# Kernel tuning notes

Measured on AMD Instinct MI355X. Metric: run time of the kernel, lower is better.

The kernel has to match this reference:

```python
"""Hybrid post-norm decoder layer stack (DeepNorm residual scaling).

Each layer is ONE mixer sub-layer with three parallel branches fed by the same
residual-stream input x (already LayerNorm-ed by the previous layer's post-norm):
  A) mLSTM matrix memory (xLSTM), chunkwise-parallel with running-max stabiliser
  B) short gated depthwise width-3 causal convolution (LFM2 / Hymba style)
  C) 4-head cross-attention into 256 fixed memory tokens
One combined input projection supplies every branch's q/k/v/gates, a SiLU gate
path per branch and three per-channel sigmoid merge gates. Each branch is
projected to D_MODEL, the branches are merged by their sigmoid gates and summed,
then one output projection; x <- LayerNorm(alpha * x + sublayer(x)).

Inputs:  x (BATCH, SEQ, D_MODEL), mem (BATCH, MEM_LEN, D_MODEL), per-layer params
         stacked on a leading DEPTH axis.
Output:  (BATCH, SEQ, D_MODEL)
"""
import jax, jax.numpy as jnp
from jax import lax
import numpy as np

D_MODEL = 4096
BATCH = 4
SEQ = 2048
DEPTH = 1

MEM_LEN = 256
M_HEADS = 8
M_QK_DIM = 256
M_V_DIM = 512
M_QK = M_HEADS * M_QK_DIM
M_V = M_HEADS * M_V_DIM
CHUNK = 64
F_BIAS_LO = 3.0
F_BIAS_HI = 6.0
CONV_WIDTH = 2048
CONV_K = 3
X_HEADS = 4
X_HEAD_DIM = 512
X_W = X_HEADS * X_HEAD_DIM
N_BRANCH = 3
SPLIT_SIZES = (M_QK, M_QK, M_V, M_V, M_V, M_HEADS, M_HEADS,
               CONV_WIDTH, CONV_WIDTH, CONV_WIDTH, CONV_WIDTH,
               X_W, X_W, N_BRANCH * D_MODEL)
VALUE_SLOTS = (2, 9)
F_SLOT = 6
D_IN = sum(SPLIT_SIZES)
DEEPNORM_ALPHA = (2 * DEPTH) ** 0.25
DEEPNORM_BETA = (8 * DEPTH) ** -0.25
LN_EPS = 1e-5


def _layernorm(x, w, b):
    xf = x.astype(jnp.float32)
    mu = xf.mean(-1, keepdims=True)
    var = jnp.mean(jnp.square(xf - mu), -1, keepdims=True)
    return ((xf - mu) * lax.rsqrt(var + LN_EPS)).astype(x.dtype) * w + b


def _mlstm_chunk(carry, inp):
    c_st, n_st, m_st = carry
    q, k, v, ig, lf = inp
    L = q.shape[2]
    b = jnp.cumsum(lf, axis=-1)
    g = b[..., -1]
    causal = jnp.tril(jnp.ones((L, L), dtype=bool))
    log_d = jnp.where(causal, b[..., :, None] - b[..., None, :] + ig[..., None, :], -jnp.inf)
    m_inter = b + m_st[..., None]
    m_t = jnp.maximum(log_d.max(-1), m_inter)
    s = jnp.einsum('bhtk,bhjk->bhtj', q, k) * jnp.exp(log_d - m_t[..., None])
    inter = jnp.exp(m_inter - m_t)
    num = jnp.einsum('bhtj,bhjv->bhtv', s, v) + inter[..., None] * jnp.einsum('bhtk,bhkv->bhtv', q, c_st)
    den = s.sum(-1) + inter * jnp.einsum('bhtk,bhk->bht', q, n_st)
    h = num / jnp.maximum(jnp.abs(den), jnp.exp(-m_t))[..., None]
    w = g[..., None] - b + ig
    m_new = jnp.maximum(g + m_st, w.max(-1))
    decay = jnp.exp(g + m_st - m_new)
    wk = jnp.exp(w - m_new[..., None])[..., None] * k
    c_new = decay[..., None, None] * c_st + jnp.einsum('bhjk,bhjv->bhkv', wk, v)
    n_new = decay[..., None] * n_st + wk.sum(2)
    return (c_new, n_new, m_new), h


def _mlstm(q, k, v, i_pre, f_pre):
    Bsz, S, H, dk = q.shape
    dv = v.shape[-1]
    nc = S // CHUNK
    f32 = jnp.float32

    def to_chunks(t):
        t = t.astype(f32).reshape((Bsz, nc, CHUNK, H) + t.shape[3:])
        return jnp.moveaxis(jnp.moveaxis(t, 1, 0), 3, 2)

    qc = to_chunks(q) * (dk ** -0.5)
    kc, vc = to_chunks(k), to_chunks(v)
    ic = to_chunks(i_pre)
    fc = jax.nn.log_sigmoid(to_chunks(f_pre))
    init = (jnp.zeros((Bsz, H, dk, dv), f32), jnp.zeros((Bsz, H, dk), f32), jnp.zeros((Bsz, H), f32))
    _, hs = lax.scan(_mlstm_chunk, init, (qc, kc, vc, ic, fc))
    hs = jnp.moveaxis(jnp.moveaxis(hs, 0, 1), 3, 2)
    return hs.reshape(Bsz, S, H, dv)


def _layer(x, mem, w_in, b_in, conv_w, mh_norm_w, w_mem_kv, w_proj_m, w_proj_c, w_proj_x, w_out, ln_w, ln_b):
    Bsz, S, _ = x.shape
    u = x @ w_in + b_in
    idx = [int(t) for t in np.cumsum(SPLIT_SIZES)[:-1]]
    mq, mk, mv, mo, mz, mi, mf, cb, cc, cx, cz, xq, xz, gates = jnp.split(u, idx, axis=-1)

    hm = _mlstm(mq.reshape(Bsz, S, M_HEADS, M_QK_DIM), mk.reshape(Bsz, S, M_HEADS, M_QK_DIM),
                mv.reshape(Bsz, S, M_HEADS, M_V_DIM), mi, mf)
    mu = hm.mean(-1, keepdims=True)
    var = jnp.mean(jnp.square(hm - mu), -1, keepdims=True)
    hm = (hm - mu) * lax.rsqrt(var + LN_EPS)
    hm = hm.reshape(Bsz, S, M_V).astype(x.dtype) * mh_norm_w
    y_m = hm * jax.nn.sigmoid(mo) * jax.nn.silu(mz)

    conv_out = lax.conv_general_dilated(cc * cx, conv_w[:, None, :], window_strides=(1,),
                                        padding=[(CONV_K - 1, 0)],
                                        dimension_numbers=('NWC', 'WIO', 'NWC'),
                                        feature_group_count=CONV_WIDTH)
    y_c = cb * conv_out * jax.nn.silu(cz)

    kv = mem @ w_mem_kv
    k_mem, v_mem = jnp.split(kv, 2, axis=-1)
    q = xq.reshape(Bsz, S, X_HEADS, X_HEAD_DIM)
    k_mem = k_mem.reshape(Bsz, -1, X_HEADS, X_HEAD_DIM)
    v_mem = v_mem.reshape(Bsz, -1, X_HEADS, X_HEAD_DIM)
    scores = jnp.einsum('bshd,bmhd->bhsm', q, k_mem).astype(jnp.float32) * (X_HEAD_DIM ** -0.5)
    p = jax.nn.softmax(scores, axis=-1).astype(x.dtype)
    attn = jnp.einsum('bhsm,bmhd->bshd', p, v_mem).reshape(Bsz, S, X_W)
    y_x = attn * jax.nn.silu(xz)

    g_m, g_c, g_x = jnp.split(jax.nn.sigmoid(gates), N_BRANCH, axis=-1)
    merged = g_m * (y_m @ w_proj_m) + g_c * (y_c @ w_proj_c) + g_x * (y_x @ w_proj_x)
    out = merged @ w_out
    return _layernorm(DEEPNORM_ALPHA * x + out, ln_w, ln_b)


def setup_inputs(seed: int = 0) -> dict:
    key = jax.random.key(seed)
    ks = jax.random.split(key, 14)
    nrm = jax.random.normal
    beta = DEEPNORM_BETA
    col_scale = jnp.concatenate([jnp.full((s,), beta if i in VALUE_SLOTS else 1.0, jnp.float32)
                                 for i, s in enumerate(SPLIT_SIZES)])
    w_in = nrm(ks[0], (DEPTH, D_MODEL, D_IN), jnp.float32) * (D_MODEL ** -0.5) * col_scale
    f_off = sum(SPLIT_SIZES[:F_SLOT])
    b_in = 0.01 * nrm(ks[1], (DEPTH, D_IN), jnp.float32)
    b_in = b_in.at[:, f_off:f_off + M_HEADS].add(jnp.linspace(F_BIAS_LO, F_BIAS_HI, M_HEADS))
    conv_w = nrm(ks[2], (DEPTH, CONV_K, CONV_WIDTH), jnp.float32) * (CONV_K ** -0.5)
    mh_norm_w = 1.0 + 0.02 * nrm(ks[3], (DEPTH, M_V), jnp.float32)
    kv_scale = jnp.concatenate([jnp.ones((X_W,), jnp.float32), jnp.full((X_W,), beta, jnp.float32)])
    w_mem_kv = nrm(ks[4], (DEPTH, D_MODEL, 2 * X_W), jnp.float32) * (D_MODEL ** -0.5) * kv_scale
    w_proj_m = nrm(ks[5], (DEPTH, M_V, D_MODEL), jnp.float32) * (M_V ** -0.5) * beta
    w_proj_c = nrm(ks[6], (DEPTH, CONV_WIDTH, D_MODEL), jnp.float32) * (CONV_WIDTH ** -0.5) * beta
    w_proj_x = nrm(ks[7], (DEPTH, X_W, D_MODEL), jnp.float32) * (X_W ** -0.5) * beta
    w_out = nrm(ks[8], (DEPTH, D_MODEL, D_MODEL), jnp.float32) * (D_MODEL ** -0.5) * beta
    ln_w = 1.0 + 0.02 * nrm(ks[9], (DEPTH, D_MODEL), jnp.float32)
    ln_b = 0.02 * nrm(ks[10], (DEPTH, D_MODEL), jnp.float32)
    x = nrm(ks[11], (BATCH, SEQ, D_MODEL), jnp.float32)
    mem = nrm(ks[12], (BATCH, MEM_LEN, D_MODEL), jnp.float32)
    return {"x": x, "mem": mem, "w_in": w_in, "b_in": b_in, "conv_w": conv_w,
            "mh_norm_w": mh_norm_w, "w_mem_kv": w_mem_kv, "w_proj_m": w_proj_m,
            "w_proj_c": w_proj_c, "w_proj_x": w_proj_x, "w_out": w_out,
            "ln_w": ln_w, "ln_b": ln_b}


def reference(x, mem, w_in, b_in, conv_w, mh_norm_w, w_mem_kv, w_proj_m, w_proj_c, w_proj_x, w_out, ln_w, ln_b):
    for l in range(DEPTH):
        x = _layer(x, mem, w_in[l], b_in[l], conv_w[l], mh_norm_w[l], w_mem_kv[l],
                   w_proj_m[l], w_proj_c[l], w_proj_x[l], w_out[l], ln_w[l], ln_b[l])
    return x
```

## Files before the change

kernel.hip:

```cpp
#include <hip/hip_runtime.h>
#include <cstdio>
#include <cstdint>

#define LAS __attribute__((address_space(3)))
#define GAS __attribute__((address_space(1)))
typedef unsigned short bf16_t;
typedef short bf16x8 __attribute__((ext_vector_type(8)));
typedef float f32x4 __attribute__((ext_vector_type(4)));
typedef float f32x2 __attribute__((ext_vector_type(2)));
typedef unsigned u32x4 __attribute__((ext_vector_type(4)));
typedef unsigned u32x2 __attribute__((ext_vector_type(2)));

constexpr int NB = 4, SEQ = 2048, T = NB * SEQ, D = 4096;
constexpr int DIN = 40976, NU = 41216;
constexpr int MEMLEN = 256, TM = NB * MEMLEN;
constexpr int UQ = 0, UK = 2048, UV = 4096, UO = 8192, UZ = 12288, UCB = 16384, UCC = 18432, UCX = 20480, UCZ = 22528,
              UXQ = 24576, UXZ = 26624, UG = 28672, UI = 40960, UF = 40968;
constexpr float LN_EPS = 1e-5f;
constexpr float DN_ALPHA = 1.189207115002721f;

constexpr size_t MiB = 1u << 20;
constexpr size_t WS_CTL = 0, CTL_ZERO_BYTES = 1 * MiB;
constexpr size_t WS_BU = 1 * MiB;
constexpr size_t WS_XB = 2 * MiB;
constexpr size_t WS_MEMB = 66 * MiB;
constexpr size_t WS_WINT = 74 * MiB;
constexpr size_t WS_WKVT = 396 * MiB;
constexpr size_t WS_WPMT = 428 * MiB;
constexpr size_t WS_WPCXT = 460 * MiB;
constexpr size_t WS_WOT = 492 * MiB;
constexpr size_t WS_U = 524 * MiB;
constexpr size_t WS_KMEM = 1168 * MiB;
constexpr size_t WS_VT = 1172 * MiB;
constexpr size_t WS_SC = 1176 * MiB;
constexpr size_t WS_PB = 1208 * MiB;
constexpr size_t WS_HRAW = 1224 * MiB;
constexpr size_t WS_YM = 1288 * MiB;
constexpr size_t WS_YCX = 1352 * MiB;
constexpr size_t WS_MERGED = 1416 * MiB;
constexpr size_t WS_END = 1480 * MiB;
constexpr int CW_BAR = 4096;

constexpr int RING_BYTES = 131072;
constexpr int LDSCTL_OFF = RING_BYTES, MISC_OFF = LDSCTL_OFF + 320;
constexpr int LDS_BYTES = 147456;
constexpr int NWAVES = 8;

__device__ __forceinline__ unsigned cvt_pk_bf16(float lo, float hi) { unsigned r; asm("v_cvt_pk_bf16_f32 %0, %1, %2" : "=v"(r) : "v"(lo), "v"(hi)); return r; }
__device__ __forceinline__ float bf_lo(unsigned w) { return __uint_as_float(w << 16); }
__device__ __forceinline__ float bf_hi(unsigned w) { return __uint_as_float(w & 0xffff0000u); }
__device__ __forceinline__ float bf2f(bf16_t h) { return __uint_as_float(((unsigned)h) << 16); }
__device__ __forceinline__ float sigmoidf_(float x) { return __builtin_amdgcn_rcpf(1.0f + __expf(-x)); }
__device__ __forceinline__ float wave_sum(float v) {
#pragma unroll
    for (int o = 1; o < 64; o <<= 1) v += __shfl_xor(v, o);
    return v;
}
__device__ __forceinline__ float wave_max(float v) {
#pragma unroll
    for (int o = 1; o < 64; o <<= 1) v = fmaxf(v, __shfl_xor(v, o));
    return v;
}
#define LDS_WAIT() asm volatile("s_waitcnt lgkmcnt(0)" ::: "memory")
#define VM_WAIT() asm volatile("s_waitcnt vmcnt(0)" ::: "memory")

namespace pg8 {
constexpr int BM = 256, BK = 64, HALF = 128, HTB = HALF * BK * 2, STAGE_BYTES = 8 * HTB;
__host__ __device__ __forceinline__ int lds_byte(int r, int c) { const int st = (r >> 4) * 2 + (c >> 5), rr = r & 15, cc = c & 31, ob = rr * 64 + cc * 2; return st * 1024 + (ob ^ (((ob >> 9) & 1) << 5)); }
__host__ __device__ __forceinline__ void stage_rc(int b, int& R, int& C) { const int st = b / 1024, sb = b % 1024, swz = sb ^ (((sb >> 9) & 1) << 5); R = (st >> 1) * 16 + swz / 64; C = (st & 1) * 32 + (swz % 64) / 2; }
__host__ __device__ __forceinline__ int perm32(int rho) { const int n = rho >> 4, i = rho & 15; return 8 * (i >> 2) + 4 * n + (i & 3); }

struct Unit { const char* A; const char* B; int nt, pm, pn, kind; };

__device__ __forceinline__ bool tile_map(long L, int nM, int nN, int& pm, int& pn) {
    const int nwg = nM * nN; if (L >= nwg) return false;
    int wgid = (int)L; { const int q = nwg / 8, r = nwg % 8, xcd = wgid % 8, off = wgid / 8; wgid = (xcd < r ? xcd * (q + 1) : r * (q + 1) + (xcd - r) * q) + off; }
    const int nig = 8 * nN, gid = wgid / nig, fm = gid * 8, gsz = (nM - fm) < 8 ? (nM - fm) : 8;
    pm = fm + ((wgid % nig) % gsz); pn = (wgid % nig) / gsz; return true;
}

template <class Epi, class Sched, bool ALIGN_EPI, bool SP2>
__device__ __forceinline__ void gemm_phase(LAS unsigned char* lds, const int lda, const int ldb, const Sched& S, const Epi& E) {
    const int tid = threadIdx.x, wid = __builtin_amdgcn_readfirstlane(tid >> 6), lane = tid & 63, wr = wid >> 2, wc = wid & 3, fr = lane & 15, fq = lane >> 4;
    unsigned voffA[2], voffB[2];
#pragma unroll
    for (int i = 0; i < 2; ++i) { int R, C; stage_rc(tid * 16 + i * 8192, R, C); const int Rb = Epi::PERM ? ((R & ~31) + perm32(R & 31)) : R;
        voffA[i] = (unsigned)(R * lda + C * 2); voffB[i] = (unsigned)(Rb * ldb + C * 2); }
    const size_t kstep = (size_t)(BK * 2);
    const size_t hstepA = (size_t)HALF * lda, hstepB = (size_t)HALF * ldb;
    const unsigned ldsw = (unsigned)wid * 1024u;
    const int aoff = lds_byte(wr * 64 + fr, fq * 8), boff = lds_byte(wc * 32 + fr, fq * 8);
#define PG8_SA(b, h) (((b) * 2 + (h)) * HTB)
#define PG8_SB(b, h) ((4 + (b) * 2 + (h)) * HTB)
#define PG8_STAGE(bufoff, gbase, voff) do { _Pragma("unroll") for (int _i = 0; _i < 2; ++_i) \
        __builtin_amdgcn_global_load_lds((const unsigned*)((const char*)(gbase) + (voff)[_i]), (LAS unsigned*)(lds + (bufoff) + ldsw + _i * 8192), 16, 0, 0); } while (0)
#define PG8_LDA(dst, b, h) do { _Pragma("unroll") for (int m = 0; m < 4; ++m) _Pragma("unroll") for (int k = 0; k < 2; ++k) dst[m][k] = *(const LAS bf16x8*)(lds + PG8_SA(b, h) + aoff + m * 2048 + k * 1024); } while (0)
#define PG8_LDB(dst, b, h) do { _Pragma("unroll") for (int n = 0; n < 2; ++n) _Pragma("unroll") for (int k = 0; k < 2; ++k) dst[n][k] = *(const LAS bf16x8*)(lds + PG8_SB(b, h) + boff + n * 2048 + k * 1024); } while (0)
#define PG8_MMA(ai, bj, At, Bt) do { __builtin_amdgcn_s_setprio(1); _Pragma("unroll") for (int m = 0; m < 4; ++m) _Pragma("unroll") for (int n = 0; n < 2; ++n) _Pragma("unroll") for (int k = 0; k < 2; ++k) \
        acc[ai][bj][m][n] = __builtin_amdgcn_mfma_f32_16x16x32_bf16(Bt[n][k], At[m][k], acc[ai][bj][m][n], 0, 0, 0); __builtin_amdgcn_s_setprio(0); } while (0)
#define PG8_WAIT_V(n) asm volatile("s_waitcnt vmcnt(" #n ")" ::: "memory")
#define PG8_WAIT_L(n) asm volatile("s_waitcnt lgkmcnt(" #n ")" ::: "memory")
#define PG8_BAR __builtin_amdgcn_s_barrier()
#define PG8_SCHED __builtin_amdgcn_sched_barrier(0)
    Unit cur, nxt; int ui = 0;
    if (!S.next(0, cur)) return;
    f32x4 acc[2][2][4][2];
#pragma unroll
    for (int a = 0; a < 2; ++a)
#pragma unroll
        for (int b = 0; b < 2; ++b)
#pragma unroll
            for (int m = 0; m < 4; ++m)
#pragma unroll
                for (int n = 0; n < 2; ++n) acc[a][b][m][n] = (f32x4){0.f, 0.f, 0.f, 0.f};
    bf16x8 At[4][2], B0[2][2], B1[2][2];
    const char* cA = cur.A; const char* cB = cur.B;
    if constexpr (SP2) {
        PG8_STAGE(PG8_SB(0, 0), cB, voffB); PG8_STAGE(PG8_SB(0, 1), cB + hstepB, voffB); PG8_STAGE(PG8_SA(0, 0), cA, voffA); PG8_STAGE(PG8_SA(0, 1), cA + hstepA, voffA);
        if (wr == 1) PG8_BAR;
        PG8_WAIT_V(2); PG8_BAR;
        PG8_STAGE(PG8_SB(1, 0), cB + kstep, voffB); PG8_STAGE(PG8_SA(1, 0), cA + kstep, voffA); PG8_STAGE(PG8_SB(1, 1), cB + hstepB + kstep, voffB);
        PG8_WAIT_V(6); PG8_BAR;
    } else {
        PG8_STAGE(PG8_SB(0, 0), cB, voffB); PG8_STAGE(PG8_SA(0, 0), cA, voffA); PG8_STAGE(PG8_SB(0, 1), cB + hstepB, voffB); PG8_STAGE(PG8_SA(0, 1), cA + hstepA, voffA);
        if (wr == 1) PG8_BAR;
        PG8_WAIT_V(4); PG8_BAR;
        PG8_STAGE(PG8_SB(1, 0), cB + kstep, voffB); PG8_STAGE(PG8_SA(1, 0), cA + kstep, voffA); PG8_STAGE(PG8_SB(1, 1), cB + hstepB + kstep, voffB);
        PG8_WAIT_V(6); PG8_BAR;
    }
    for (;;) {
        const bool has_next = S.next(ui + 1, nxt);
        const char* nA = has_next ? nxt.A : cA; const char* nB = has_next ? nxt.B : cB;
        const int nt = cur.nt;
        for (int t = 0; t < nt; t += 2) {
            const bool last = (t == nt - 2);
            const char* a1 = cA + (size_t)(t + 1) * kstep;
            const char* a2 = last ? nA : cA + (size_t)(t + 2) * kstep; const char* b2 = last ? nB : cB + (size_t)(t + 2) * kstep;
            const char* a3 = a2 + kstep; const char* b3 = b2 + kstep;
            if constexpr (SP2) {
            PG8_LDB(B0, 0, 0); PG8_LDB(B1, 0, 1); PG8_SCHED; PG8_LDA(At, 0, 0); PG8_STAGE(PG8_SA(1, 1), a1 + hstepA, voffA);
            PG8_WAIT_V(8); PG8_WAIT_L(0); PG8_BAR; PG8_MMA(0, 0, At, B0); PG8_MMA(0, 1, At, B1); PG8_BAR; PG8_SCHED;
            PG8_LDA(At, 0, 1); PG8_STAGE(PG8_SB(0, 0), b2, voffB); PG8_STAGE(PG8_SB(0, 1), b2 + hstepB, voffB); PG8_STAGE(PG8_SA(0, 0), a2, voffA);
            PG8_WAIT_V(8); PG8_WAIT_L(0); PG8_BAR; PG8_MMA(1, 0, At, B0); PG8_MMA(1, 1, At, B1); PG8_BAR; PG8_SCHED;
            PG8_LDB(B0, 1, 0); PG8_LDB(B1, 1, 1); PG8_SCHED; PG8_LDA(At, 1, 0); PG8_STAGE(PG8_SA(0, 1), a2 + hstepA, voffA);
            PG8_WAIT_V(8); PG8_WAIT_L(0); PG8_BAR; PG8_MMA(0, 0, At, B0); PG8_MMA(0, 1, At, B1); PG8_BAR; PG8_SCHED;
            PG8_LDA(At, 1, 1); PG8_STAGE(PG8_SB(1, 0), b3, voffB); PG8_STAGE(PG8_SB(1, 1), b3 + hstepB, voffB); PG8_STAGE(PG8_SA(1, 0), a3, voffA);
            PG8_WAIT_V(8); PG8_WAIT_L(0); PG8_BAR; PG8_MMA(1, 0, At, B0); PG8_MMA(1, 1, At, B1); PG8_BAR; PG8_SCHED;
            } else {
            PG8_LDB(B0, 0, 0); PG8_SCHED; PG8_LDA(At, 0, 0); PG8_STAGE(PG8_SA(1, 1), a1 + hstepA, voffA);
            PG8_WAIT_L(8); PG8_BAR; PG8_WAIT_L(0); PG8_MMA(0, 0, At, B0); PG8_BAR; PG8_SCHED;
            PG8_LDB(B1, 0, 1); PG8_STAGE(PG8_SB(0, 0), b2, voffB);
            PG8_BAR; PG8_WAIT_L(0); PG8_MMA(0, 1, At, B1); PG8_BAR;
            PG8_LDA(At, 0, 1); PG8_STAGE(PG8_SA(0, 0), a2, voffA);
            PG8_BAR; PG8_WAIT_L(0); PG8_MMA(1, 0, At, B0); PG8_BAR; PG8_SCHED;
            PG8_STAGE(PG8_SB(0, 1), b2 + hstepB, voffB);
            PG8_WAIT_V(6); PG8_BAR; PG8_MMA(1, 1, At, B1); PG8_BAR;
            PG8_LDB(B0, 1, 0); PG8_SCHED; PG8_LDA(At, 1, 0); PG8_STAGE(PG8_SA(0, 1), a2 + hstepA, voffA);
            PG8_WAIT_L(8); PG8_BAR; PG8_WAIT_L(0); PG8_MMA(0, 0, At, B0); PG8_BAR; PG8_SCHED;
            PG8_LDB(B1, 1, 1); PG8_STAGE(PG8_SB(1, 0), b3, voffB);
            PG8_BAR; PG8_WAIT_L(0); PG8_MMA(0, 1, At, B1); PG8_BAR;
            PG8_LDA(At, 1, 1); PG8_STAGE(PG8_SA(1, 0), a3, voffA);
            PG8_BAR; PG8_WAIT_L(0); PG8_MMA(1, 0, At, B0); PG8_BAR; PG8_SCHED;
            PG8_STAGE(PG8_SB(1, 1), b3 + hstepB, voffB);
            PG8_WAIT_V(6); PG8_BAR; PG8_MMA(1, 1, At, B1); PG8_BAR;
            }
        }
        if constexpr (ALIGN_EPI) { if (wr == 0) PG8_BAR; }
        E(acc, cur, wr, wc, fr, fq);
        if (!has_next) break;
#pragma unroll
        for (int a = 0; a < 2; ++a)
#pragma unroll
            for (int b = 0; b < 2; ++b)
#pragma unroll
                for (int m = 0; m < 4; ++m)
#pragma unroll
                    for (int n = 0; n < 2; ++n) acc[a][b][m][n] = (f32x4){0.f, 0.f, 0.f, 0.f};
        cur = nxt; cA = nA; cB = nB; ++ui;
        if constexpr (ALIGN_EPI) { if (wr == 1) PG8_BAR; }
    }
    PG8_WAIT_V(0);
    if constexpr (!ALIGN_EPI) { if (wr == 0) PG8_BAR; }
    PG8_BAR;
#undef PG8_SA
#undef PG8_SB
#undef PG8_STAGE
#undef PG8_LDA
#undef PG8_LDB
#undef PG8_MMA
#undef PG8_WAIT_V
#undef PG8_WAIT_L
#undef PG8_BAR
#undef PG8_SCHED
}
}
using pg8::Unit;

#define XB_TMO      128
#define XB_XCNT(j)  (256  + 64 * (j))
#define XB_XSUB(j)  (1280 + 64 * (j))
#define XB_XGEN(j)  (2304 + 64 * (j))
#define XB_TOP      3328
#define XB_TOPGEN   3392
#define XCD_BAR_WORDS 3456
#define XB_SPIN_CAP (1u << 18)

__device__ __forceinline__ unsigned xb_ld(unsigned* p)              { return __hip_atomic_load(p, __ATOMIC_RELAXED, __HIP_MEMORY_SCOPE_AGENT); }
__device__ __forceinline__ unsigned xb_add(unsigned* p, unsigned v) { return __hip_atomic_fetch_add(p, v, __ATOMIC_RELAXED, __HIP_MEMORY_SCOPE_AGENT); }
__device__ __forceinline__ unsigned xb_xcc_id() { return (unsigned)__builtin_amdgcn_s_getreg((3 << 11) | 20) & 0xFu; }
#define XB_SPIN(cond, bar) do { unsigned _sp = 0; while (cond) { __builtin_amdgcn_s_sleep(1); \
    if ((++_sp & 255u) == 0u) { if (xb_ld(&(bar)[XB_TMO])) break; if (_sp > XB_SPIN_CAP) { atomicAdd(&(bar)[XB_TMO], 1u); break; } } } } while (0)

struct XcdBarrier { unsigned* bar; unsigned x; volatile LAS unsigned* st; };

__device__ __forceinline__ XcdBarrier xcd_barrier_post(unsigned* bar, volatile LAS unsigned* st) {
    XcdBarrier b; b.bar = bar; b.x = xb_xcc_id(); b.st = st;
    if (threadIdx.x == 0) (void)xb_add(&bar[XB_XCNT(b.x)], 1u);
    return b;
}
__device__ __forceinline__ void xcd_barrier_complete(unsigned* bar, unsigned x, unsigned& nloc, unsigned& nx) {
    const unsigned G = gridDim.x * gridDim.y * gridDim.z;
    unsigned sum, cnt, mine, sp = 0u;
    for (;;) {
        sum = 0u; cnt = 0u; mine = 0u;
#pragma unroll
        for (unsigned j = 0; j < 16; ++j) { const unsigned c = xb_ld(&bar[XB_XCNT(j)]); sum += c; cnt += (c > 0u) ? 1u : 0u; mine = (j == x) ? c : mine; }
        if (sum == G) break;
        __builtin_amdgcn_s_sleep(1);
        if ((++sp & 255u) == 0u) { if (xb_ld(&bar[XB_TMO])) break; if (sp > XB_SPIN_CAP) { atomicAdd(&bar[XB_TMO], 1u); break; } }
    }
    nloc = mine > 0u ? mine : 1u; nx = cnt > 0u ? cnt : 1u;
}
__device__ __forceinline__ void xcd_barrier(const XcdBarrier& b) {
    asm volatile("s_waitcnt vmcnt(0)" ::: "memory");
    __syncthreads();
    if (threadIdx.x == 0) {
        unsigned* bar = b.bar;
        __builtin_amdgcn_s_waitcnt(0);
        unsigned nloc = b.st[0], nx = b.st[1];
        if (nloc == 0u) { xcd_barrier_complete(bar, b.x, nloc, nx); b.st[0] = nloc; b.st[1] = nx; }
        const unsigned old = xb_add(&bar[XB_XSUB(b.x)], 1u);
        const unsigned gen = old / nloc;
        if (old + 1u == (gen + 1u) * nloc) {
            __builtin_amdgcn_fence(__ATOMIC_RELEASE, "agent");
            asm volatile("s_waitcnt vmcnt(0)" ::: "memory");
            const unsigned og = xb_add(&bar[XB_TOP], 1u);
            const unsigned tg = og / nx;
            if (og + 1u == (tg + 1u) * nx) xb_add(&bar[XB_TOPGEN], 1u);
            else XB_SPIN(xb_ld(&bar[XB_TOPGEN]) == tg, bar);
            __builtin_amdgcn_fence(__ATOMIC_ACQUIRE, "agent");
            xb_add(&bar[XB_XGEN(b.x)], 1u);
            asm volatile("s_waitcnt vmcnt(0)" ::: "memory");
        } else {
            XB_SPIN(xb_ld(&bar[XB_XGEN(b.x)]) == gen, bar);
            __builtin_amdgcn_fence(__ATOMIC_ACQUIRE, "agent");
            asm volatile("s_waitcnt vmcnt(0)" ::: "memory");
        }
    }
    __syncthreads();
}

struct Params {
    const float *x, *mem, *w_in, *b_in, *conv_w, *mh_norm_w, *w_mem_kv, *w_proj_m, *w_proj_c, *w_proj_x, *w_out, *ln_w, *ln_b;
    float* out; unsigned char* ws;
    int ph_lo, ph_hi;
};

__device__ __forceinline__ void transpose_item(const float* src, size_t src_ld, int col0, int ncv, bf16_t* dst, size_t dst_ld, int n0, int k0, LAS unsigned* scr, int lane) {
    const float* sp = src + (size_t)k0 * src_ld + col0 + lane;
    if (ncv > 0) {
#pragma unroll 8
        for (int i = 0; i < 32; ++i) {
            float a = 0.f, b = 0.f;
            if (lane < ncv) { a = sp[(size_t)(2 * i) * src_ld]; b = sp[(size_t)(2 * i + 1) * src_ld]; }
            scr[i * 65 + lane] = cvt_pk_bf16(a, b);
        }
    } else {
#pragma unroll 8
        for (int i = 0; i < 32; ++i) scr[i * 65 + lane] = 0u;
    }
    LDS_WAIT(); asm volatile("" ::: "memory");
    const int c = lane & 7;
#pragma unroll
    for (int j = 0; j < 8; ++j) {
        const int n = (lane >> 3) + 8 * j; const LAS unsigned* s = scr + (4 * c) * 65 + n;
        u32x4 o; o.x = s[0]; o.y = s[65]; o.z = s[130]; o.w = s[195];
        *(u32x4*)(dst + (size_t)(n0 + n) * dst_ld + k0 + 8 * c) = o;
    }
    LDS_WAIT(); asm volatile("" ::: "memory");
}
__device__ __forceinline__ void cvt_row(const float* src, bf16_t* dst, int lane) {
    const f32x4* s = (const f32x4*)src + lane; u32x2* d = (u32x2*)dst + lane;
#pragma unroll
    for (int j = 0; j < 16; ++j) { const f32x4 v = s[64 * j]; u32x2 o; o.x = cvt_pk_bf16(v.x, v.y); o.y = cvt_pk_bf16(v.z, v.w); d[64 * j] = o; }
}
__device__ __forceinline__ void p0_prologue(const Params& p, LAS unsigned char* lds, int gw, int NGW, int wave, int lane) {
    LAS unsigned* scr = (LAS unsigned*)(lds + wave * 8448);
    unsigned char* ws = p.ws;
    bf16_t* WINT = (bf16_t*)(ws + WS_WINT); bf16_t* WKVT = (bf16_t*)(ws + WS_WKVT); bf16_t* WPMT = (bf16_t*)(ws + WS_WPMT);
    bf16_t* WPCXT = (bf16_t*)(ws + WS_WPCXT); bf16_t* WOT = (bf16_t*)(ws + WS_WOT);
    constexpr int I_IN = 64 * 644, I_KV = 64 * 64, I_PM = 64 * 64, I_PC = 32 * 64, I_PX = 32 * 64, I_O = 64 * 64;
    constexpr int NITEMS = I_IN + I_KV + I_PM + I_PC + I_PX + I_O;
    for (int it = gw; it < NITEMS; it += NGW) {
        int r = it;
        if (r < I_IN) { const int kb = r / 644, nb = r % 644, n0 = nb * 64; int col0, ncv;
            if (n0 < 16384) { col0 = n0; ncv = 64; } else if (n0 < 40960) { col0 = n0 + 16; ncv = 64; } else if (n0 == 40960) { col0 = 16384; ncv = 16; } else { col0 = 0; ncv = 0; }
            transpose_item(p.w_in, DIN, col0, ncv, WINT, D, n0, kb * 64, scr, lane); continue; }
        r -= I_IN;
        if (r < I_KV) { transpose_item(p.w_mem_kv, 4096, (r % 64) * 64, 64, WKVT, 4096, (r % 64) * 64, (r / 64) * 64, scr, lane); continue; }
        r -= I_KV;
        if (r < I_PM) { transpose_item(p.w_proj_m, 4096, (r % 64) * 64, 64, WPMT, 4096, (r % 64) * 64, (r / 64) * 64, scr, lane); continue; }
        r -= I_PM;
        if (r < I_PC) { transpose_item(p.w_proj_c, 4096, (r % 64) * 64, 64, WPCXT, 4096, (r % 64) * 64, (r / 64) * 64, scr, lane); continue; }
        r -= I_PC;
        if (r < I_PX) { transpose_item(p.w_proj_x, 4096, (r % 64) * 64, 64, WPCXT + 2048, 4096, (r % 64) * 64, (r / 64) * 64, scr, lane); continue; }
        r -= I_PX;
        transpose_item(p.w_out, 4096, (r % 64) * 64, 64, WOT, 4096, (r % 64) * 64, (r / 64) * 64, scr, lane);
    }
    bf16_t* XB = (bf16_t*)(ws + WS_XB); bf16_t* MEMB = (bf16_t*)(ws + WS_MEMB);
    for (int m = gw; m < T; m += NGW) cvt_row(p.x + (size_t)m * D, XB + (size_t)m * D, lane);
    for (int m = gw; m < TM; m += NGW) cvt_row(p.mem + (size_t)m * D, MEMB + (size_t)m * D, lane);
    float* BU = (float*)(ws + WS_BU);
    for (int c = gw * 64 + lane; c < NU; c += NGW * 64) {
        float v = 0.f;
        if (c < 16384) v = p.b_in[c]; else if (c < 40960) v = p.b_in[c + 16]; else if (c < 40976) v = p.b_in[16384 + (c - 40960)];
        BU[c] = v;
    }
}

__device__ __forceinline__ int act_of(int c0) {
    if (c0 >= UO && c0 < UZ) return 1;
    if (c0 >= UZ && c0 < UCB) return 2;
    if (c0 >= UCZ && c0 < UXQ) return 2;
    if (c0 >= UXZ && c0 < UG) return 2;
    if (c0 >= UG && c0 < UI) return 1;
    return 0;
}
struct SchedP1 {
    int G, c; const char *xb, *memb, *wint, *wkvt;
    __device__ __forceinline__ bool next(int i, Unit& u) const {
        long L = (long)i * G + c;
        if (L < 5152) { pg8::tile_map(L, 32, 161, u.pm, u.pn); u.A = xb + (size_t)u.pm * 256 * 8192; u.B = wint + (size_t)u.pn * 256 * 8192; u.nt = 64; u.kind = 0; return true; }
        L -= 5152;
        if (L < 32) { u.pm = (int)L / 8; u.pn = (int)L % 8; u.A = memb + (size_t)u.pm * 256 * 8192; u.B = wkvt + (size_t)u.pn * 256 * 8192; u.nt = 64; u.kind = 1; return true; }
        L -= 32;
        if (L < 32) { u.pm = (int)L / 4; u.pn = (int)L % 4; u.A = wkvt + (size_t)(2048 + u.pm * 256) * 8192; u.B = memb + (size_t)u.pn * 256 * 8192; u.nt = 64; u.kind = 2; return true; }
        return false;
    }
};
struct EpiP1 {
    static constexpr bool PERM = true;
    bf16_t* U; const float* bU; bf16_t* KMEM; bf16_t* VT;
    __device__ __forceinline__ void operator()(const f32x4 (&acc)[2][2][4][2], const Unit& u, int wr, int wc, int fr, int fq) const {
        asm volatile("" : "+v"(fr), "+v"(fq));
        bf16_t* base; int ldc; const float* bias; int act = 0; float sc = 1.f;
        if (u.kind == 0) { const int c0 = u.pn * 256; base = U + (size_t)u.pm * 256 * NU + c0; ldc = NU; bias = bU + c0; act = act_of(c0); if (c0 < UK) sc = 0.0625f; }
        else if (u.kind == 1) { base = KMEM + (size_t)u.pm * 256 * 2048 + u.pn * 256; ldc = 2048; bias = nullptr; }
        else { base = VT + (size_t)u.pm * 256 * 1024 + u.pn * 256; ldc = 1024; bias = nullptr; }
        const int row0 = wr * 64 + fr, col0 = wc * 32 + 8 * fq;
        f32x4 bv[2][2];
#pragma unroll
        for (int bj = 0; bj < 2; ++bj)
#pragma unroll
            for (int n = 0; n < 2; ++n) bv[bj][n] = bias ? *(const f32x4*)(bias + col0 + bj * 128 + 4 * n) : (f32x4){0.f, 0.f, 0.f, 0.f};
#pragma unroll
        for (int ai = 0; ai < 2; ++ai)
#pragma unroll
            for (int m = 0; m < 4; ++m) { bf16_t* rowp = base + (size_t)(row0 + ai * 128 + m * 16) * ldc + col0;
#pragma unroll
                for (int bj = 0; bj < 2; ++bj) { f32x4 v0 = acc[ai][bj][m][0] + bv[bj][0], v1 = acc[ai][bj][m][1] + bv[bj][1];
                    if (act) {
#pragma unroll
                        for (int j = 0; j < 4; ++j) { const float s0 = sigmoidf_(v0[j]), s1 = sigmoidf_(v1[j]); v0[j] = (act == 1) ? s0 : v0[j] * s0; v1[j] = (act == 1) ? s1 : v1[j] * s1; } }
                    v0 = v0 * sc; v1 = v1 * sc;
                    u32x4 w; w.x = cvt_pk_bf16(v0[0], v0[1]); w.y = cvt_pk_bf16(v0[2], v0[3]); w.z = cvt_pk_bf16(v1[0], v1[1]); w.w = cvt_pk_bf16(v1[2], v1[3]);
                    *(u32x4*)(rowp + bj * 128) = w; } }
    }
};
struct SchedQK {
    int G, c; const char *u, *kmem;
    __device__ __forceinline__ bool next(int i, Unit& un) const {
        const int L = i * G + c; if (L >= 128) return false;
        const int head = L & 3, rt = L >> 2;
        un.pm = rt; un.pn = head; un.A = u + ((size_t)rt * 256 * NU + UXQ + head * 512) * 2; un.B = kmem + ((size_t)(rt >> 3) * 256 * 2048 + head * 512) * 2; un.nt = 8; un.kind = 0; return true;
    }
};
struct EpiSC {
    static constexpr bool PERM = false;
    float* SC;
    __device__ __forceinline__ void operator()(const f32x4 (&acc)[2][2][4][2], const Unit& u, int wr, int wc, int fr, int fq) const {
        asm volatile("" : "+v"(fr), "+v"(fq));
        const float sc = 0.04419417382415922f;
        float* base = SC + (size_t)u.pm * 256 * 1024 + u.pn * 256;
        const int row0 = wr * 64 + fr, col0 = wc * 32 + 4 * fq;
#pragma unroll
        for (int ai = 0; ai < 2; ++ai)
#pragma unroll
            for (int m = 0; m < 4; ++m) { float* rowp = base + (size_t)(row0 + ai * 128 + m * 16) * 1024 + col0;
#pragma unroll
                for (int bj = 0; bj < 2; ++bj)
#pragma unroll
                    for (int n = 0; n < 2; ++n) *(f32x4*)(rowp + bj * 128 + n * 16) = acc[ai][bj][m][n] * sc; }
    }
};
struct SchedPV {
    int G, c; const char *pb, *vt;
    __device__ __forceinline__ bool next(int i, Unit& un) const {
        const int L = i * G + c; if (L >= 256) return false;
        const int n2 = L & 1, head = (L >> 1) & 3, rt = L >> 3;
        un.pm = rt; un.pn = head * 2 + n2; un.A = pb + ((size_t)rt * 256 * 1024 + head * 256) * 2; un.B = vt + ((size_t)(head * 512 + n2 * 256) * 1024 + (rt >> 3) * 256) * 2; un.nt = 4; un.kind = 0; return true;
    }
};
struct EpiPV {
    static constexpr bool PERM = true;
    const bf16_t* U; bf16_t* YCX;
    __device__ __forceinline__ void operator()(const f32x4 (&acc)[2][2][4][2], const Unit& u, int wr, int wc, int fr, int fq) const {
        asm volatile("" : "+v"(fr), "+v"(fq));
        const bf16_t* zb = U + (size_t)u.pm * 256 * NU + UXZ + u.pn * 256;
        bf16_t* ob = YCX + (size_t)u.pm * 256 * 4096 + 2048 + u.pn * 256;
        const int row0 = wr * 64 + fr, col0 = wc * 32 + 8 * fq;
#pragma unroll
        for (int ai = 0; ai < 2; ++ai)
#pragma unroll
            for (int m = 0; m < 4; ++m) { const size_t r = (size_t)(row0 + ai * 128 + m * 16);
#pragma unroll
                for (int bj = 0; bj < 2; ++bj) { const u32x4 z = *(const u32x4*)(zb + r * NU + col0 + bj * 128);
                    const f32x4 v0 = acc[ai][bj][m][0], v1 = acc[ai][bj][m][1];
                    u32x4 w; w.x = cvt_pk_bf16(v0[0] * bf_lo(z.x), v0[1] * bf_hi(z.x)); w.y = cvt_pk_bf16(v0[2] * bf_lo(z.y), v0[3] * bf_hi(z.y));
                    w.z = cvt_pk_bf16(v1[0] * bf_lo(z.z), v1[1] * bf_hi(z.z)); w.w = cvt_pk_bf16(v1[2] * bf_lo(z.w), v1[3] * bf_hi(z.w));
                    *(u32x4*)(ob + r * 4096 + col0 + bj * 128) = w; }
                asm volatile("" ::: "memory"); }
    }
};
struct SchedMerge {
    int G, c; const char *ym, *ycx, *wpmt, *wpcxt;
    __device__ __forceinline__ bool next(int i, Unit& u) const {
        const int r = i / 3, br = i - 3 * r;
        if (!pg8::tile_map((long)r * G + c, 32, 16, u.pm, u.pn)) return false;
        u.kind = br;
        if (br == 0) { u.A = ym + (size_t)u.pm * 256 * 8192; u.B = wpmt + (size_t)u.pn * 256 * 8192; u.nt = 64; }
        else { u.A = ycx + (size_t)u.pm * 256 * 8192 + (br == 2 ? 4096 : 0); u.B = wpcxt + (size_t)u.pn * 256 * 8192 + (br == 2 ? 4096 : 0); u.nt = 32; }
        return true;
    }
};
struct EpiMerge {
    static constexpr bool PERM = false;
    const bf16_t* U; float* scr; bf16_t* MERGED;
    __device__ __forceinline__ void operator()(const f32x4 (&acc)[2][2][4][2], const Unit& u, int wr, int wc, int fr, int fq) const {
        asm volatile("" : "+v"(fr), "+v"(fq));
        const int br = u.kind;
        const bf16_t* gb = U + (size_t)u.pm * 256 * NU + UG + br * 4096 + u.pn * 256;
        const size_t ob = (size_t)u.pm * 256 * 4096 + u.pn * 256;
        const int row0 = wr * 64 + fr, col0 = wc * 32 + 4 * fq;
#pragma unroll
        for (int ai = 0; ai < 2; ++ai)
#pragma unroll
            for (int m = 0; m < 4; ++m) { const size_t r = (size_t)(row0 + ai * 128 + m * 16);
#pragma unroll
                for (int bj = 0; bj < 2; ++bj)
#pragma unroll
                    for (int n = 0; n < 2; ++n) { const int cc = col0 + bj * 128 + n * 16;
                        const u32x2 g = *(const u32x2*)(gb + r * NU + cc);
                        f32x4 v = acc[ai][bj][m][n]; v[0] *= bf_lo(g.x); v[1] *= bf_hi(g.x); v[2] *= bf_lo(g.y); v[3] *= bf_hi(g.y);
                        float* sp = scr + ob + r * 4096 + cc;
                        if (br != 0) v = v + *(const f32x4*)sp;
                        if (br != 2) *(f32x4*)sp = v;
                        else { u32x2 w; w.x = cvt_pk_bf16(v[0], v[1]); w.y = cvt_pk_bf16(v[2], v[3]); *(u32x2*)(MERGED + ob + r * 4096 + cc) = w; } }
                asm volatile("" ::: "memory"); }
    }
};
struct SchedOut {
    int G, c; const char *merged, *wot;
    __device__ __forceinline__ bool next(int i, Unit& u) const {
        if (!pg8::tile_map((long)i * G + c, 32, 16, u.pm, u.pn)) return false;
        u.A = merged + (size_t)u.pm * 256 * 8192; u.B = wot + (size_t)u.pn * 256 * 8192; u.nt = 64; u.kind = 0; return true;
    }
};
struct EpiOut {
    static constexpr bool PERM = false;
    const float* x; float* out;
    __device__ __forceinline__ void operator()(const f32x4 (&acc)[2][2][4][2], const Unit& u, int wr, int wc, int fr, int fq) const {
        asm volatile("" : "+v"(fr), "+v"(fq));
        const size_t ob = (size_t)u.pm * 256 * 4096 + u.pn * 256;
        const int row0 = wr * 64 + fr, col0 = wc * 32 + 4 * fq;
#pragma unroll
        for (int ai = 0; ai < 2; ++ai)
#pragma unroll
            for (int m = 0; m < 4; ++m) { const size_t r = (size_t)(row0 + ai * 128 + m * 16);
#pragma unroll
                for (int bj = 0; bj < 2; ++bj)
#pragma unroll
                    for (int n = 0; n < 2; ++n) { const size_t o = ob + r * 4096 + col0 + bj * 128 + n * 16;
                        const f32x4 xv = *(const f32x4*)(x + o);
                        *(f32x4*)(out + o) = xv * DN_ALPHA + acc[ai][bj][m][n]; }
                asm volatile("" ::: "memory"); }
    }
};

__device__ __forceinline__ void conv_phase(const Params& p, int gtid, int NGT) {
    const bf16_t* U = (const bf16_t*)(p.ws + WS_U); bf16_t* YCX = (bf16_t*)(p.ws + WS_YCX);
    for (int idx = gtid; idx < T * 256; idx += NGT) {
        const int t = idx >> 8, c = (idx & 255) * 8, tl = t & (SEQ - 1);
        const bf16_t* row = U + (size_t)t * NU;
        const u32x4 cb = *(const u32x4*)(row + UCB + c), cz = *(const u32x4*)(row + UCZ + c);
        const unsigned cbw[4] = {cb.x, cb.y, cb.z, cb.w}, czw[4] = {cz.x, cz.y, cz.z, cz.w};
        float accv[8];
#pragma unroll
        for (int j = 0; j < 8; ++j) accv[j] = 0.f;
#pragma unroll
        for (int w = 0; w < 3; ++w) {
            const int dt = 2 - w;
            if (tl >= dt) {
                const bf16_t* r2 = row - (size_t)dt * NU;
                const u32x4 a = *(const u32x4*)(r2 + UCC + c), b = *(const u32x4*)(r2 + UCX + c);
                const unsigned aw[4] = {a.x, a.y, a.z, a.w}, bw[4] = {b.x, b.y, b.z, b.w};
                const f32x4 w0 = *(const f32x4*)(p.conv_w + w * 2048 + c), w1 = *(const f32x4*)(p.conv_w + w * 2048 + c + 4);
                const float wv[8] = {w0[0], w0[1], w0[2], w0[3], w1[0], w1[1], w1[2], w1[3]};
#pragma unroll
                for (int j = 0; j < 4; ++j) { accv[2 * j] += wv[2 * j] * (bf_lo(aw[j]) * bf_lo(bw[j])); accv[2 * j + 1] += wv[2 * j + 1] * (bf_hi(aw[j]) * bf_hi(bw[j])); }
            }
        }
        u32x4 o; unsigned ow[4];
#pragma unroll
        for (int j = 0; j < 4; ++j) ow[j] = cvt_pk_bf16(bf_lo(cbw[j]) * accv[2 * j] * bf_lo(czw[j]), bf_hi(cbw[j]) * accv[2 * j + 1] * bf_hi(czw[j]));
        o.x = ow[0]; o.y = ow[1]; o.z = ow[2]; o.w = ow[3];
        *(u32x4*)(YCX + (size_t)t * 4096 + c) = o;
    }
}
__device__ __forceinline__ void softmax_phase(const Params& p, int gw, int NGW, int lane) {
    const float* SC = (const float*)(p.ws + WS_SC); bf16_t* PB = (bf16_t*)(p.ws + WS_PB);
    for (int it = gw; it < T * 4; it += NGW) {
        const f32x4 s = *(const f32x4*)(SC + (size_t)it * 256 + 4 * lane);
        const float mx = wave_max(fmaxf(fmaxf(s[0], s[1]), fmaxf(s[2], s[3])));
        const float e0 = __expf(s[0] - mx), e1 = __expf(s[1] - mx), e2 = __expf(s[2] - mx), e3 = __expf(s[3] - mx);
        const float inv = 1.0f / wave_sum((e0 + e1) + (e2 + e3));
        u32x2 o; o.x = cvt_pk_bf16(e0 * inv, e1 * inv); o.y = cvt_pk_bf16(e2 * inv, e3 * inv);
        *(u32x2*)(PB + (size_t)it * 256 + 4 * lane) = o;
    }
}
__device__ __forceinline__ void ym_phase(const Params& p, int gw, int NGW, int lane) {
    const bf16_t* U = (const bf16_t*)(p.ws + WS_U); const bf16_t* HR = (const bf16_t*)(p.ws + WS_HRAW); bf16_t* YM = (bf16_t*)(p.ws + WS_YM);
    for (int it = gw; it < T * 8; it += NGW) {
        const int t = it >> 3, h = it & 7, c = h * 512 + 8 * lane;
        const u32x4 hv = *(const u32x4*)(HR + (size_t)t * 4096 + c);
        const u32x4 mo = *(const u32x4*)(U + (size_t)t * NU + UO + c), mz = *(const u32x4*)(U + (size_t)t * NU + UZ + c);
        const f32x4 w0 = *(const f32x4*)(p.mh_norm_w + c), w1 = *(const f32x4*)(p.mh_norm_w + c + 4);
        float v[8] = {bf_lo(hv.x), bf_hi(hv.x), bf_lo(hv.y), bf_hi(hv.y), bf_lo(hv.z), bf_hi(hv.z), bf_lo(hv.w), bf_hi(hv.w)};
        float s = 0.f;
#pragma unroll
        for (int j = 0; j < 8; ++j) s += v[j];
        const float mean = wave_sum(s) * (1.0f / 512.0f);
        float q = 0.f;
#pragma unroll
        for (int j = 0; j < 8; ++j) { v[j] -= mean; q += v[j] * v[j]; }
        const float rstd = 1.0f / sqrtf(wave_sum(q) * (1.0f / 512.0f) + LN_EPS);
        const float g[8] = {bf_lo(mo.x) * bf_lo(mz.x), bf_hi(mo.x) * bf_hi(mz.x), bf_lo(mo.y) * bf_lo(mz.y), bf_hi(mo.y) * bf_hi(mz.y),
                            bf_lo(mo.z) * bf_lo(mz.z), bf_hi(mo.z) * bf_hi(mz.z), bf_lo(mo.w) * bf_lo(mz.w), bf_hi(mo.w) * bf_hi(mz.w)};
        const float wv[8] = {w0[0], w0[1], w0[2], w0[3], w1[0], w1[1], w1[2], w1[3]};
        u32x4 o; unsigned ow[4];
#pragma unroll
        for (int j = 0; j < 4; ++j) ow[j] = cvt_pk_bf16(v[2 * j] * rstd * wv[2 * j] * g[2 * j], v[2 * j + 1] * rstd * wv[2 * j + 1] * g[2 * j + 1]);
        o.x = ow[0]; o.y = ow[1]; o.z = ow[2]; o.w = ow[3];
        *(u32x4*)(YM + (size_t)t * 4096 + c) = o;
    }
}
__device__ __forceinline__ void ln_phase(const Params& p, int gw, int NGW, int lane) {
    for (int m = gw; m < T; m += NGW) {
        f32x4* r = (f32x4*)(p.out + (size_t)m * D) + lane;
        f32x4 v[16]; float s = 0.f;
#pragma unroll
        for (int j = 0; j < 16; ++j) { v[j] = r[64 * j]; s += (v[j][0] + v[j][1]) + (v[j][2] + v[j][3]); }
        const float mean = wave_sum(s) * (1.0f / D); float q = 0.f;
#pragma unroll
        for (int j = 0; j < 16; ++j) { v[j] = v[j] - mean; q += (v[j][0] * v[j][0] + v[j][1] * v[j][1]) + (v[j][2] * v[j][2] + v[j][3] * v[j][3]); }
        const float rstd = 1.0f / sqrtf(wave_sum(q) * (1.0f / D) + LN_EPS);
#pragma unroll
        for (int j = 0; j < 16; ++j) { const f32x4 w = *((const f32x4*)p.ln_w + lane + 64 * j), b = *((const f32x4*)p.ln_b + lane + 64 * j); r[64 * j] = v[j] * rstd * w + b; }
    }
}

__device__ __forceinline__ void mlstm_naive(const Params& p, LAS unsigned char* lds, int unit, int wave, int lane) {
    const int s = unit & 7, h = (unit >> 3) & 7, b = unit >> 6;
    LAS float* part = (LAS float*)lds;
    LAS float* pden = part + 2 * 8 * 64;
    const bf16_t* Ub = (const bf16_t*)(p.ws + WS_U) + (size_t)(b * SEQ) * NU;
    bf16_t* HR = (bf16_t*)(p.ws + WS_HRAW) + (size_t)(b * SEQ) * 4096 + h * 512 + s * 64 + lane;
    float C[32], n[32];
#pragma unroll
    for (int d = 0; d < 32; ++d) { C[d] = 0.f; n[d] = 0.f; }
    float m = 0.f;
    for (int t = 0; t < SEQ; ++t) {
        const bf16_t* row = Ub + (size_t)t * NU;
        u32x4 kk[4], qq[4];
#pragma unroll
        for (int j = 0; j < 4; ++j) { kk[j] = *(const u32x4*)(row + UK + h * 256 + wave * 32 + 8 * j); qq[j] = *(const u32x4*)(row + UQ + h * 256 + wave * 32 + 8 * j); }
        const float vv = bf2f(row[UV + h * 512 + s * 64 + lane]);
        const float ig = bf2f(row[UI + h]), fp = bf2f(row[UF + h]);
        const float lf = fminf(fp, 0.f) - log1pf(__expf(-fabsf(fp)));
        const float mn = fmaxf(lf + m, ig), fd = __expf(lf + m - mn), iw = __expf(ig - mn);
        m = mn;
        float num = 0.f, den = 0.f;
#pragma unroll
        for (int j = 0; j < 4; ++j) {
            const unsigned kw[4] = {kk[j].x, kk[j].y, kk[j].z, kk[j].w}, qw[4] = {qq[j].x, qq[j].y, qq[j].z, qq[j].w};
#pragma unroll
            for (int e = 0; e < 4; ++e) {
                const int d = 8 * j + 2 * e;
                const float k0 = iw * bf_lo(kw[e]), k1 = iw * bf_hi(kw[e]), q0 = bf_lo(qw[e]), q1 = bf_hi(qw[e]);
                C[d] = fd * C[d] + k0 * vv; n[d] = fd * n[d] + k0; num += q0 * C[d]; den += q0 * n[d];
                C[d + 1] = fd * C[d + 1] + k1 * vv; n[d + 1] = fd * n[d + 1] + k1; num += q1 * C[d + 1]; den += q1 * n[d + 1];
            }
        }
        const int buf = t & 1;
        part[(buf * 8 + wave) * 64 + lane] = num; if (lane == 0) pden[buf * 8 + wave] = den;
        __syncthreads();
        if (wave == (t & 7)) {
            float nt_ = 0.f, dt_ = 0.f;
#pragma unroll
            for (int w = 0; w < 8; ++w) { nt_ += part[(buf * 8 + w) * 64 + lane]; dt_ += pden[buf * 8 + w]; }
            const float hv = nt_ / fmaxf(fabsf(dt_), __expf(-m));
            HR[(size_t)t * 4096] = (bf16_t)(cvt_pk_bf16(hv, 0.f) & 0xffffu);
        }
    }
    __syncthreads();
}

constexpr int ML_RS = 528, ML_VS = 160;
constexpr int ML_Q = 0, ML_K = 64 * ML_RS, ML_V = 2 * 64 * ML_RS, ML_VSC = ML_V + 64 * ML_VS, ML_CT = ML_VSC + 64 * ML_VS, ML_END = ML_CT + 80 * ML_RS;
static_assert(ML_END <= RING_BYTES, "mLSTM LDS map");
typedef short s16x4 __attribute__((ext_vector_type(4)));
__device__ __forceinline__ bf16x8 tr_pair(const LAS unsigned char* a0, const LAS unsigned char* a1) {
    const s16x4 lo = __builtin_amdgcn_ds_read_tr16_b64_v4i16((LAS s16x4*)a0), hi = __builtin_amdgcn_ds_read_tr16_b64_v4i16((LAS s16x4*)a1);
    return (bf16x8){lo[0], lo[1], lo[2], lo[3], hi[0], hi[1], hi[2], hi[3]};
}
__device__ __forceinline__ void mlstm_unit(const Params& p, LAS unsigned char* lds, int unit, int wave, int lane, int tid) {
    const int s = unit & 7, h = (unit >> 3) & 7, b = unit >> 6;
    const int g = lane >> 4, li = lane & 15, q4 = li >> 2, p4 = lane & 3;
    const int tt = wave >> 1, vh = wave & 1;
    const bf16_t* U = (const bf16_t*)(p.ws + WS_U) + (size_t)(b * SEQ) * NU;
    bf16_t* HR = (bf16_t*)(p.ws + WS_HRAW) + (size_t)(b * SEQ) * 4096 + h * 512 + s * 64;
    const int srow = tid >> 5, sch = tid & 31, vrow = tid >> 3, vch = tid & 7;
    for (int i = tid; i < (80 * ML_RS) / 16; i += NWAVES * 64) *(LAS u32x4*)(lds + ML_CT + 16 * i) = (u32x4){0u, 0u, 0u, 0u};
    if (tid < 64) {
        *(LAS u32x4*)(lds + ML_V + tid * ML_VS + 128) = (u32x4){0x3F80u, 0u, 0u, 0u}; *(LAS u32x4*)(lds + ML_V + tid * ML_VS + 144) = (u32x4){0u, 0u, 0u, 0u};
        *(LAS u32x4*)(lds + ML_VSC + tid * ML_VS + 128) = (u32x4){0u, 0u, 0u, 0u}; *(LAS u32x4*)(lds + ML_VSC + tid * ML_VS + 144) = (u32x4){0u, 0u, 0u, 0u};
    }
    f32x4 cacc[2][5];
#pragma unroll
    for (int a = 0; a < 2; ++a)
#pragma unroll
        for (int v = 0; v < 5; ++v) cacc[a][v] = (f32x4){0.f, 0.f, 0.f, 0.f};
    float m_st = 0.f;
    u32x4 rq[4], rk[4], rv; float ig_n, fp_n;
#define ML_PREFETCH(c) do { const bf16_t* base_ = U + (size_t)((c) * 64) * NU; \
        _Pragma("unroll") for (int i_ = 0; i_ < 4; ++i_) { rq[i_] = *(const u32x4*)(base_ + (size_t)(srow + 16 * i_) * NU + UQ + h * 256 + sch * 8); \
                                                          rk[i_] = *(const u32x4*)(base_ + (size_t)(srow + 16 * i_) * NU + UK + h * 256 + sch * 8); } \
        rv = *(const u32x4*)(base_ + (size_t)vrow * NU + UV + h * 512 + s * 64 + vch * 8); \
        ig_n = bf2f(base_[(size_t)lane * NU + UI + h]); fp_n = bf2f(base_[(size_t)lane * NU + UF + h]); } while (0)
    ML_PREFETCH(0);
    for (int c = 0; c < SEQ / 64; ++c) {
        const float ig = ig_n, fp = fp_n;
        const float lf = fminf(fp, 0.f) - log1pf(__expf(-fabsf(fp)));
        float bs = lf;
#pragma unroll
        for (int o = 1; o < 64; o <<= 1) { const float t_ = __shfl_up(bs, o); if (lane >= o) bs += t_; }
        const float Cj = ig - bs; float cm = Cj;
#pragma unroll
        for (int o = 1; o < 64; o <<= 1) { const float t_ = __shfl_up(cm, o); if (lane >= o) cm = fmaxf(cm, t_); }
        const float Mt = fmaxf(cm, m_st);
        const float gsum = __shfl(bs, 63), M63 = __shfl(Mt, 63);
        const float scale = __expf(Cj - M63), inter = __expf(m_st - Mt), emt = __expf(-(bs + Mt)), decay = __expf(m_st - M63);
        if (c > 0) {
#pragma unroll
            for (int a = 0; a < 2; ++a)
#pragma unroll
                for (int v = 0; v < 5; ++v) { u32x2 w; w.x = cvt_pk_bf16(cacc[a][v][0], cacc[a][v][1]); w.y = cvt_pk_bf16(cacc[a][v][2], cacc[a][v][3]);
                    *(LAS u32x2*)(lds + ML_CT + (16 * v + li) * ML_RS + (16 * (2 * wave + a) + 4 * g) * 2) = w; }
        }
#pragma unroll
        for (int i = 0; i < 4; ++i) { *(LAS u32x4*)(lds + ML_Q + (srow + 16 * i) * ML_RS + sch * 16) = rq[i]; *(LAS u32x4*)(lds + ML_K + (srow + 16 * i) * ML_RS + sch * 16) = rk[i]; }
        *(LAS u32x4*)(lds + ML_V + vrow * ML_VS + vch * 16) = rv;
        { const float sc = __shfl(scale, vrow); u32x4 o;
          o.x = cvt_pk_bf16(bf_lo(rv.x) * sc, bf_hi(rv.x) * sc); o.y = cvt_pk_bf16(bf_lo(rv.y) * sc, bf_hi(rv.y) * sc);
          o.z = cvt_pk_bf16(bf_lo(rv.z) * sc, bf_hi(rv.z) * sc); o.w = cvt_pk_bf16(bf_lo(rv.w) * sc, bf_hi(rv.w) * sc);
          *(LAS u32x4*)(lds + ML_VSC + vrow * ML_VS + vch * 16) = o; }
        if (tid < 64) *(LAS bf16_t*)(lds + ML_VSC + tid * ML_VS + 128) = (bf16_t)(cvt_pk_bf16(scale, 0.f) & 0xffffu);
        __syncthreads();
        if (c + 1 < SEQ / 64) ML_PREFETCH(c + 1);
        const int tcol = 16 * tt + li;
        const float Mt_t = __shfl(Mt, tcol), inter_t = __shfl(inter, tcol), emt_t = __shfl(emt, tcol);
        bf16x8 Bq[8]; f32x4 sacc[4];
#pragma unroll
        for (int j = 0; j < 4; ++j) sacc[j] = (f32x4){0.f, 0.f, 0.f, 0.f};
#pragma unroll
        for (int ks = 0; ks < 8; ++ks) {
            Bq[ks] = *(const LAS bf16x8*)(lds + ML_Q + tcol * ML_RS + g * 16 + ks * 64);
#pragma unroll
            for (int jt = 0; jt < 4; ++jt) if (jt <= tt) {
                const bf16x8 Ak = *(const LAS bf16x8*)(lds + ML_K + (16 * jt + li) * ML_RS + g * 16 + ks * 64);
                sacc[jt] = __builtin_amdgcn_mfma_f32_16x16x32_bf16(Ak, Bq[ks], sacc[jt], 0, 0, 0); }
        }
        bf16x8 sp[2];
#pragma unroll
        for (int ks2 = 0; ks2 < 2; ++ks2) {
            float sv[8];
#pragma unroll
            for (int e = 0; e < 8; ++e) { const int jt = 2 * ks2 + (e >> 2), j = 16 * jt + 4 * g + (e & 3);
                const float cj = __shfl(Cj, j);
                sv[e] = (j <= tcol) ? sacc[jt][e & 3] * __expf(cj - Mt_t) : 0.f; }
            const unsigned w0 = cvt_pk_bf16(sv[0], sv[1]), w1 = cvt_pk_bf16(sv[2], sv[3]), w2 = cvt_pk_bf16(sv[4], sv[5]), w3 = cvt_pk_bf16(sv[6], sv[7]);
            sp[ks2] = (bf16x8){(short)(w0 & 0xffff), (short)(w0 >> 16), (short)(w1 & 0xffff), (short)(w1 >> 16), (short)(w2 & 0xffff), (short)(w2 >> 16), (short)(w3 & 0xffff), (short)(w3 >> 16)};
        }
        f32x4 pacc[3];
#pragma unroll
        for (int a = 0; a < 3; ++a) pacc[a] = (f32x4){0.f, 0.f, 0.f, 0.f};
#pragma unroll
        for (int ks = 0; ks < 8; ++ks)
#pragma unroll
            for (int a = 0; a < 3; ++a) { const int vt = (a == 2) ? 4 : 2 * vh + a;
                const bf16x8 Ac = *(const LAS bf16x8*)(lds + ML_CT + (16 * vt + li) * ML_RS + g * 16 + ks * 64);
                pacc[a] = __builtin_amdgcn_mfma_f32_16x16x32_bf16(Ac, Bq[ks], pacc[a], 0, 0, 0); }
#pragma unroll
        for (int a = 0; a < 3; ++a) pacc[a] = pacc[a] * inter_t;
#pragma unroll
        for (int ks2 = 0; ks2 < 2; ++ks2)
#pragma unroll
            for (int a = 0; a < 3; ++a) { const int vt = (a == 2) ? 4 : 2 * vh + a;
                const LAS unsigned char* ad = lds + ML_V + (32 * ks2 + 4 * g + q4) * ML_VS + (16 * vt + 4 * p4) * 2;
                const bf16x8 Av = tr_pair(ad, ad + 16 * ML_VS);
                pacc[a] = __builtin_amdgcn_mfma_f32_16x16x32_bf16(Av, sp[ks2], pacc[a], 0, 0, 0); }
        { const float den = __shfl(pacc[2][0], li);
          const float inv = 1.0f / fmaxf(fabsf(den), emt_t);
          bf16_t* hp = HR + (size_t)(c * 64 + tcol) * 4096 + 4 * g;
#pragma unroll
          for (int a = 0; a < 2; ++a) { u32x2 w; w.x = cvt_pk_bf16(pacc[a][0] * inv, pacc[a][1] * inv); w.y = cvt_pk_bf16(pacc[a][2] * inv, pacc[a][3] * inv);
              *(u32x2*)(hp + 16 * (2 * vh + a)) = w; } }
#pragma unroll
        for (int a = 0; a < 2; ++a)
#pragma unroll
            for (int v = 0; v < 5; ++v) cacc[a][v] = cacc[a][v] * decay;
#pragma unroll
        for (int ks2 = 0; ks2 < 2; ++ks2) {
            bf16x8 Ak[2];
#pragma unroll
            for (int a = 0; a < 2; ++a) { const LAS unsigned char* ad = lds + ML_K + (32 * ks2 + 8 * g + q4) * ML_RS + (16 * (2 * wave + a) + 4 * p4) * 2; Ak[a] = tr_pair(ad, ad + 4 * ML_RS); }
#pragma unroll
            for (int v = 0; v < 5; ++v) { const LAS unsigned char* ad = lds + ML_VSC + (32 * ks2 + 8 * g + q4) * ML_VS + (16 * v + 4 * p4) * 2;
                const bf16x8 Bv = tr_pair(ad, ad + 4 * ML_VS);
#pragma unroll
                for (int a = 0; a < 2; ++a) cacc[a][v] = __builtin_amdgcn_mfma_f32_16x16x32_bf16(Ak[a], Bv, cacc[a][v], 0, 0, 0); }
        }
        m_st = gsum + M63;
        __syncthreads();
    }
#undef ML_PREFETCH
}

__global__ void __launch_bounds__(NWAVES * 64, 2) mk_fwd(Params p) {
    extern __shared__ __attribute__((aligned(16))) unsigned char lds_raw[];
    LAS unsigned char* lds = (LAS unsigned char*)lds_raw;
    volatile LAS unsigned* MISC = (volatile LAS unsigned*)(lds + MISC_OFF);
    const int tid = threadIdx.x, lane = tid & 63, wave = __builtin_amdgcn_readfirstlane(tid >> 6);
    const int G = gridDim.x, bx = blockIdx.x;
    const int vcu = (G % 8 == 0) ? (bx % 8) * (G / 8) + bx / 8 : bx;
    const int gw = vcu * NWAVES + wave, NGW = G * NWAVES;
    unsigned char* ws = p.ws;
    unsigned* ctl = (unsigned*)(ws + WS_CTL);
    for (int u = tid; u < (LDS_BYTES - LDSCTL_OFF) / 4; u += NWAVES * 64) ((LAS unsigned*)(lds + LDSCTL_OFF))[u] = 0u;
    __syncthreads();
    const bool one_launch = (p.ph_lo == 0 && p.ph_hi >= 8);
    XcdBarrier bar; bar.bar = ctl + CW_BAR; bar.x = 0; bar.st = nullptr;
    if (one_launch) bar = xcd_barrier_post(ctl + CW_BAR, MISC + 8);
    const int lo = p.ph_lo, hi = p.ph_hi;
#define IN(k) (lo <= (k) && (k) < hi)
#define GRID_BAR() do { if (one_launch) xcd_barrier(bar); } while (0)

    if (IN(0)) { p0_prologue(p, lds, gw, NGW, wave, lane); GRID_BAR(); }
    if (IN(1)) {
        SchedP1 S{G, bx, (const char*)(ws + WS_XB), (const char*)(ws + WS_MEMB), (const char*)(ws + WS_WINT), (const char*)(ws + WS_WKVT)};
        EpiP1 E{(bf16_t*)(ws + WS_U), (const float*)(ws + WS_BU), (bf16_t*)(ws + WS_KMEM), (bf16_t*)(ws + WS_VT)};
        pg8::gemm_phase<EpiP1, SchedP1, true, true>(lds, 8192, 8192, S, E);
        GRID_BAR();
    }
    if (IN(2)) {
        { SchedQK S{G, bx, (const char*)(ws + WS_U), (const char*)(ws + WS_KMEM)}; EpiSC E{(float*)(ws + WS_SC)};
          pg8::gemm_phase<EpiSC, SchedQK, true, true>(lds, NU * 2, 4096, S, E); }
        conv_phase(p, vcu * (NWAVES * 64) + tid, G * NWAVES * 64);
        __syncthreads();
        #if defined(MK_NAIVE_MLSTM)
        for (int unit = bx; unit < 256; unit += G) mlstm_naive(p, lds, unit, wave, lane);
#else
        for (int unit = bx; unit < 256; unit += G) mlstm_unit(p, lds, unit, wave, lane, tid);
#endif
        GRID_BAR();
    }
    if (IN(3)) { softmax_phase(p, gw, NGW, lane); ym_phase(p, gw, NGW, lane); GRID_BAR(); }
    if (IN(4)) {
        SchedPV S{G, bx, (const char*)(ws + WS_PB), (const char*)(ws + WS_VT)}; EpiPV E{(const bf16_t*)(ws + WS_U), (bf16_t*)(ws + WS_YCX)};
        pg8::gemm_phase<EpiPV, SchedPV, true, true>(lds, 2048, 2048, S, E);
        GRID_BAR();
    }
    if (IN(5)) {
        SchedMerge S{G, bx, (const char*)(ws + WS_YM), (const char*)(ws + WS_YCX), (const char*)(ws + WS_WPMT), (const char*)(ws + WS_WPCXT)};
        EpiMerge E{(const bf16_t*)(ws + WS_U), p.out, (bf16_t*)(ws + WS_MERGED)};
        pg8::gemm_phase<EpiMerge, SchedMerge, true, true>(lds, 8192, 8192, S, E);
        GRID_BAR();
    }
    if (IN(6)) {
        SchedOut S{G, bx, (const char*)(ws + WS_MERGED), (const char*)(ws + WS_WOT)}; EpiOut E{p.x, p.out};
        pg8::gemm_phase<EpiOut, SchedOut, true, true>(lds, 8192, 8192, S, E);
        GRID_BAR();
    }
    if (IN(7)) ln_phase(p, gw, NGW, lane);
#undef IN
#undef GRID_BAR
}

#ifndef MK_N_LAUNCHES
#define MK_N_LAUNCHES 1
#endif
extern "C" void kernel_launch(void* const* d_in, const int* in_sizes, int n_in, void* d_out, int out_size, void* d_ws, size_t ws_size, hipStream_t stream) {
    static int grid = 0;
    if (grid == 0) {
        if (n_in != 13 || out_size != T * D || ws_size < WS_END) { fprintf(stderr, "kernel_launch: unexpected shapes (n_in %d out %d ws %zu)\n", n_in, out_size, ws_size); grid = -1; return; }
        int dev = 0, cus = 0, per_cu = 0;
        if (hipGetDevice(&dev) != hipSuccess || hipDeviceGetAttribute(&cus, hipDeviceAttributeMultiprocessorCount, dev) != hipSuccess) { grid = -1; return; }
        if (hipFuncSetAttribute((const void*)mk_fwd, hipFuncAttributeMaxDynamicSharedMemorySize, LDS_BYTES) != hipSuccess) { fprintf(stderr, "kernel_launch: hipFuncSetAttribute failed\n"); grid = -1; return; }
        if (hipOccupancyMaxActiveBlocksPerMultiprocessor(&per_cu, (const void*)mk_fwd, NWAVES * 64, LDS_BYTES) != hipSuccess || per_cu < 1)
            fprintf(stderr, "kernel_launch: note: occupancy query reports %d\n", per_cu);
        (void)hipGetLastError();
        grid = cus;
    }
    if (grid < 0) return;
    (void)hipMemsetAsync((char*)d_ws + WS_CTL, 0, CTL_ZERO_BYTES, stream);
    Params p{};
    p.x = (const float*)d_in[0]; p.mem = (const float*)d_in[1]; p.w_in = (const float*)d_in[2]; p.b_in = (const float*)d_in[3];
    p.conv_w = (const float*)d_in[4]; p.mh_norm_w = (const float*)d_in[5]; p.w_mem_kv = (const float*)d_in[6]; p.w_proj_m = (const float*)d_in[7];
    p.w_proj_c = (const float*)d_in[8]; p.w_proj_x = (const float*)d_in[9]; p.w_out = (const float*)d_in[10]; p.ln_w = (const float*)d_in[11]; p.ln_b = (const float*)d_in[12];
    p.out = (float*)d_out; p.ws = (unsigned char*)d_ws;
    if (MK_N_LAUNCHES == 1) { p.ph_lo = 0; p.ph_hi = 8; hipLaunchKernelGGL(mk_fwd, dim3(grid), dim3(NWAVES * 64), LDS_BYTES, stream, p); }
    else for (int k = 0; k < 8; ++k) { p.ph_lo = k; p.ph_hi = k + 1; hipLaunchKernelGGL(mk_fwd, dim3(grid), dim3(NWAVES * 64), LDS_BYTES, stream, p); }
}
```

Measured before the change: 4.038 ms.

## Pre-pack GEMM operands into LDS-tile image layout and stage epilogue stores via LDS

Weights and activations are converted in the prologue straight into a packed, swizzled per-tile layout that matches the LDS image, so GEMM stages load contiguous 16 KiB blocks instead of strided rows. Producers of the merge and out-projection inputs also write this packed layout. The P1 epilogue now stages bf16 output through a per-wave LDS buffer to issue coalesced nontemporal stores, and the VT transpose is folded into the kind-1 GEMM. The merge epilogue keeps branch sums in registers across units instead of an fp32 scratch round trip. This adds LDS usage and complexity, and risks layout mismatches.

```diff
diff --git a/kernel.hip b/kernel.hip
--- a/kernel.hip
+++ b/kernel.hip
@@ -43,7 +43,9 @@
 
 constexpr int RING_BYTES = 131072;
 constexpr int LDSCTL_OFF = RING_BYTES, MISC_OFF = LDSCTL_OFF + 320;
-constexpr int LDS_BYTES = 147456;
+constexpr int EPI_OFF = RING_BYTES + 1024, EPI_WAVE_BYTES = 16 * 144;
+constexpr int LDS_BYTES = 163840;
+static_assert(EPI_OFF + 8 * EPI_WAVE_BYTES <= LDS_BYTES, "LDS map");
 constexpr int NWAVES = 8;
 
 __device__ __forceinline__ unsigned cvt_pk_bf16(float lo, float hi) { unsigned r; asm("v_cvt_pk_bf16_f32 %0, %1, %2" : "=v"(r) : "v"(lo), "v"(hi)); return r; }
@@ -79,15 +81,15 @@
     pm = fm + ((wgid % nig) % gsz); pn = (wgid % nig) / gsz; return true;
 }
 
-template <class Epi, class Sched, bool ALIGN_EPI, bool SP2>
+template <class Epi, class Sched, bool ALIGN_EPI, bool SP2, bool APACK, bool BPACK>
 __device__ __forceinline__ void gemm_phase(LAS unsigned char* lds, const int lda, const int ldb, const Sched& S, const Epi& E) {
     const int tid = threadIdx.x, wid = __builtin_amdgcn_readfirstlane(tid >> 6), lane = tid & 63, wr = wid >> 2, wc = wid & 3, fr = lane & 15, fq = lane >> 4;
     unsigned voffA[2], voffB[2];
 #pragma unroll
     for (int i = 0; i < 2; ++i) { int R, C; stage_rc(tid * 16 + i * 8192, R, C); const int Rb = Epi::PERM ? ((R & ~31) + perm32(R & 31)) : R;
-        voffA[i] = (unsigned)(R * lda + C * 2); voffB[i] = (unsigned)(Rb * ldb + C * 2); }
-    const size_t kstep = (size_t)(BK * 2);
-    const size_t hstepA = (size_t)HALF * lda, hstepB = (size_t)HALF * ldb;
+        voffA[i] = APACK ? (unsigned)(tid * 16 + i * 8192) : (unsigned)(R * lda + C * 2); voffB[i] = BPACK ? (unsigned)(tid * 16 + i * 8192) : (unsigned)(Rb * ldb + C * 2); }
+    const size_t kstepA = APACK ? (size_t)16384 : (size_t)(BK * 2), kstepB = BPACK ? (size_t)16384 : (size_t)(BK * 2);
+    const size_t hstepA = APACK ? (size_t)lda : (size_t)HALF * lda, hstepB = BPACK ? (size_t)ldb : (size_t)HALF * ldb;
     const unsigned ldsw = (unsigned)wid * 1024u;
     const int aoff = lds_byte(wr * 64 + fr, fq * 8), boff = lds_byte(wc * 32 + fr, fq * 8);
 #define PG8_SA(b, h) (((b) * 2 + (h)) * HTB)
@@ -119,24 +121,25 @@
         PG8_STAGE(PG8_SB(0, 0), cB, voffB); PG8_STAGE(PG8_SB(0, 1), cB + hstepB, voffB); PG8_STAGE(PG8_SA(0, 0), cA, voffA); PG8_STAGE(PG8_SA(0, 1), cA + hstepA, voffA);
         if (wr == 1) PG8_BAR;
         PG8_WAIT_V(2); PG8_BAR;
-        PG8_STAGE(PG8_SB(1, 0), cB + kstep, voffB); PG8_STAGE(PG8_SA(1, 0), cA + kstep, voffA); PG8_STAGE(PG8_SB(1, 1), cB + hstepB + kstep, voffB);
+        PG8_STAGE(PG8_SB(1, 0), cB + kstepB, voffB); PG8_STAGE(PG8_SA(1, 0), cA + kstepA, voffA); PG8_STAGE(PG8_SB(1, 1), cB + hstepB + kstepB, voffB);
         PG8_WAIT_V(6); PG8_BAR;
     } else {
         PG8_STAGE(PG8_SB(0, 0), cB, voffB); PG8_STAGE(PG8_SA(0, 0), cA, voffA); PG8_STAGE(PG8_SB(0, 1), cB + hstepB, voffB); PG8_STAGE(PG8_SA(0, 1), cA + hstepA, voffA);
         if (wr == 1) PG8_BAR;
         PG8_WAIT_V(4); PG8_BAR;
-        PG8_STAGE(PG8_SB(1, 0), cB + kstep, voffB); PG8_STAGE(PG8_SA(1, 0), cA + kstep, voffA); PG8_STAGE(PG8_SB(1, 1), cB + hstepB + kstep, voffB);
+        PG8_STAGE(PG8_SB(1, 0), cB + kstepB, voffB); PG8_STAGE(PG8_SA(1, 0), cA + kstepA, voffA); PG8_STAGE(PG8_SB(1, 1), cB + hstepB + kstepB, voffB);
         PG8_WAIT_V(6); PG8_BAR;
     }
     for (;;) {
         const bool has_next = S.next(ui + 1, nxt);
         const char* nA = has_next ? nxt.A : cA; const char* nB = has_next ? nxt.B : cB;
         const int nt = cur.nt;
+#pragma clang loop unroll(disable)
         for (int t = 0; t < nt; t += 2) {
             const bool last = (t == nt - 2);
-            const char* a1 = cA + (size_t)(t + 1) * kstep;
-            const char* a2 = last ? nA : cA + (size_t)(t + 2) * kstep; const char* b2 = last ? nB : cB + (size_t)(t + 2) * kstep;
-            const char* a3 = a2 + kstep; const char* b3 = b2 + kstep;
+            const char* a1 = cA + (size_t)(t + 1) * kstepA;
+            const char* a2 = last ? nA : cA + (size_t)(t + 2) * kstepA; const char* b2 = last ? nB : cB + (size_t)(t + 2) * kstepB;
+            const char* a3 = a2 + kstepA; const char* b3 = b2 + kstepB;
             if constexpr (SP2) {
             PG8_LDB(B0, 0, 0); PG8_LDB(B1, 0, 1); PG8_SCHED; PG8_LDA(At, 0, 0); PG8_STAGE(PG8_SA(1, 1), a1 + hstepA, voffA);
             PG8_WAIT_V(8); PG8_WAIT_L(0); PG8_BAR; PG8_MMA(0, 0, At, B0); PG8_MMA(0, 1, At, B1); PG8_BAR; PG8_SCHED;
@@ -168,6 +171,7 @@
         if constexpr (ALIGN_EPI) { if (wr == 0) PG8_BAR; }
         E(acc, cur, wr, wc, fr, fq);
         if (!has_next) break;
+        if (!(Epi::KEEP && cur.kind != 2)) {
 #pragma unroll
         for (int a = 0; a < 2; ++a)
 #pragma unroll
@@ -176,6 +180,7 @@
                 for (int m = 0; m < 4; ++m)
 #pragma unroll
                     for (int n = 0; n < 2; ++n) acc[a][b][m][n] = (f32x4){0.f, 0.f, 0.f, 0.f};
+        }
         cur = nxt; cA = nA; cB = nB; ++ui;
         if constexpr (ALIGN_EPI) { if (wr == 1) PG8_BAR; }
     }
@@ -195,6 +200,8 @@
 }
 }
 using pg8::Unit;
+constexpr size_t PKB = 16384;
+__device__ __forceinline__ size_t pk_off(int row, int col, int ktiles) { return ((size_t)(row >> 7) * ktiles + (col >> 6)) * PKB + pg8::lds_byte(row & 127, col & 63); }
 
 #define XB_TMO      128
 #define XB_XCNT(j)  (256  + 64 * (j))
@@ -266,60 +273,63 @@
     int ph_lo, ph_hi;
 };
 
-__device__ __forceinline__ void transpose_item(const float* src, size_t src_ld, int col0, int ncv, bf16_t* dst, size_t dst_ld, int n0, int k0, LAS unsigned* scr, int lane) {
+__device__ __forceinline__ void transpose_item_pk(const float* src, size_t src_ld, int col0, int ncv, unsigned char* img, int ktiles, int n0, int k0, LAS unsigned* scr, int lane, int kdst_off = 0) {
     const float* sp = src + (size_t)k0 * src_ld + col0 + lane;
     if (ncv > 0) {
 #pragma unroll 8
         for (int i = 0; i < 32; ++i) {
             float a = 0.f, b = 0.f;
             if (lane < ncv) { a = sp[(size_t)(2 * i) * src_ld]; b = sp[(size_t)(2 * i + 1) * src_ld]; }
-            scr[i * 65 + lane] = cvt_pk_bf16(a, b);
+            scr[i * 66 + lane] = cvt_pk_bf16(a, b);
         }
     } else {
 #pragma unroll 8
-        for (int i = 0; i < 32; ++i) scr[i * 65 + lane] = 0u;
+        for (int i = 0; i < 32; ++i) scr[i * 66 + lane] = 0u;
     }
     LDS_WAIT(); asm volatile("" ::: "memory");
-    const int c = lane & 7;
-#pragma unroll
-    for (int j = 0; j < 8; ++j) {
-        const int n = (lane >> 3) + 8 * j; const LAS unsigned* s = scr + (4 * c) * 65 + n;
-        u32x4 o; o.x = s[0]; o.y = s[65]; o.z = s[130]; o.w = s[195];
-        *(u32x4*)(dst + (size_t)(n0 + n) * dst_ld + k0 + 8 * c) = o;
+    const int rr = lane >> 2, ch = lane & 3;
+    unsigned char* blk = img + ((size_t)(2 * (n0 >> 8)) * ktiles + ((k0 + kdst_off) >> 6)) * PKB;
+    const int wcs = (n0 >> 6) & 3;
+#pragma unroll
+    for (int sub = 0; sub < 8; ++sub) {
+        const int grp = sub >> 2, np = (sub >> 1) & 1, k32 = sub & 1;
+        const int nl = 32 * grp + 8 * (rr >> 2) + 4 * np + (rr & 3);
+        const LAS unsigned* s = scr + (16 * k32 + 4 * ch) * 66 + nl;
+        u32x4 o; o.x = s[0]; o.y = s[66]; o.z = s[132]; o.w = s[198];
+        const int rho = 32 * wcs + 16 * np + rr;
+        *(u32x4*)(blk + (size_t)grp * ktiles * PKB + pg8::lds_byte(rho, 32 * k32 + 8 * ch)) = o;
     }
     LDS_WAIT(); asm volatile("" ::: "memory");
 }
-__device__ __forceinline__ void cvt_row(const float* src, bf16_t* dst, int lane) {
-    const f32x4* s = (const f32x4*)src + lane; u32x2* d = (u32x2*)dst + lane;
-#pragma unroll
-    for (int j = 0; j < 16; ++j) { const f32x4 v = s[64 * j]; u32x2 o; o.x = cvt_pk_bf16(v.x, v.y); o.y = cvt_pk_bf16(v.z, v.w); d[64 * j] = o; }
+__device__ __forceinline__ void cvt_item_pk(const float* src, unsigned char* img, int item, int lane) {
+    const int rg = item >> 7, cg = item & 127, rr = lane >> 2, ch = lane & 3, row = rg * 16 + rr, col = cg * 32 + 8 * ch;
+    const f32x4 a = *(const f32x4*)(src + (size_t)row * 4096 + col), b = *(const f32x4*)(src + (size_t)row * 4096 + col + 4);
+    u32x4 o; o.x = cvt_pk_bf16(a[0], a[1]); o.y = cvt_pk_bf16(a[2], a[3]); o.z = cvt_pk_bf16(b[0], b[1]); o.w = cvt_pk_bf16(b[2], b[3]);
+    *(u32x4*)(img + pk_off(row, col, 64)) = o;
 }
 __device__ __forceinline__ void p0_prologue(const Params& p, LAS unsigned char* lds, int gw, int NGW, int wave, int lane) {
     LAS unsigned* scr = (LAS unsigned*)(lds + wave * 8448);
     unsigned char* ws = p.ws;
-    bf16_t* WINT = (bf16_t*)(ws + WS_WINT); bf16_t* WKVT = (bf16_t*)(ws + WS_WKVT); bf16_t* WPMT = (bf16_t*)(ws + WS_WPMT);
-    bf16_t* WPCXT = (bf16_t*)(ws + WS_WPCXT); bf16_t* WOT = (bf16_t*)(ws + WS_WOT);
     constexpr int I_IN = 64 * 644, I_KV = 64 * 64, I_PM = 64 * 64, I_PC = 32 * 64, I_PX = 32 * 64, I_O = 64 * 64;
     constexpr int NITEMS = I_IN + I_KV + I_PM + I_PC + I_PX + I_O;
     for (int it = gw; it < NITEMS; it += NGW) {
         int r = it;
         if (r < I_IN) { const int kb = r / 644, nb = r % 644, n0 = nb * 64; int col0, ncv;
             if (n0 < 16384) { col0 = n0; ncv = 64; } else if (n0 < 40960) { col0 = n0 + 16; ncv = 64; } else if (n0 == 40960) { col0 = 16384; ncv = 16; } else { col0 = 0; ncv = 0; }
-            transpose_item(p.w_in, DIN, col0, ncv, WINT, D, n0, kb * 64, scr, lane); continue; }
+            transpose_item_pk(p.w_in, DIN, col0, ncv, ws + WS_WINT, 64, n0, kb * 64, scr, lane); continue; }
         r -= I_IN;
-        if (r < I_KV) { transpose_item(p.w_mem_kv, 4096, (r % 64) * 64, 64, WKVT, 4096, (r % 64) * 64, (r / 64) * 64, scr, lane); continue; }
+        if (r < I_KV) { transpose_item_pk(p.w_mem_kv, 4096, (r % 64) * 64, 64, ws + WS_WKVT, 64, (r % 64) * 64, (r / 64) * 64, scr, lane); continue; }
         r -= I_KV;
-        if (r < I_PM) { transpose_item(p.w_proj_m, 4096, (r % 64) * 64, 64, WPMT, 4096, (r % 64) * 64, (r / 64) * 64, scr, lane); continue; }
+        if (r < I_PM) { transpose_item_pk(p.w_proj_m, 4096, (r % 64) * 64, 64, ws + WS_WPMT, 64, (r % 64) * 64, (r / 64) * 64, scr, lane); continue; }
         r -= I_PM;
-        if (r < I_PC) { transpose_item(p.w_proj_c, 4096, (r % 64) * 64, 64, WPCXT, 4096, (r % 64) * 64, (r / 64) * 64, scr, lane); continue; }
+        if (r < I_PC) { transpose_item_pk(p.w_proj_c, 4096, (r % 64) * 64, 64, ws + WS_WPCXT, 64, (r % 64) * 64, (r / 64) * 64, scr, lane); continue; }
         r -= I_PC;
-        if (r < I_PX) { transpose_item(p.w_proj_x, 4096, (r % 64) * 64, 64, WPCXT + 2048, 4096, (r % 64) * 64, (r / 64) * 64, scr, lane); continue; }
+        if (r < I_PX) { transpose_item_pk(p.w_proj_x, 4096, (r % 64) * 64, 64, ws + WS_WPCXT, 64, (r % 64) * 64, (r / 64) * 64, scr, lane, 2048); continue; }
         r -= I_PX;
-        transpose_item(p.w_out, 4096, (r % 64) * 64, 64, WOT, 4096, (r % 64) * 64, (r / 64) * 64, scr, lane);
-    }
-    bf16_t* XB = (bf16_t*)(ws + WS_XB); bf16_t* MEMB = (bf16_t*)(ws + WS_MEMB);
-    for (int m = gw; m < T; m += NGW) cvt_row(p.x + (size_t)m * D, XB + (size_t)m * D, lane);
-    for (int m = gw; m < TM; m += NGW) cvt_row(p.mem + (size_t)m * D, MEMB + (size_t)m * D, lane);
+        transpose_item_pk(p.w_out, 4096, (r % 64) * 64, 64, ws + WS_WOT, 64, (r % 64) * 64, (r / 64) * 64, scr, lane);
+    }
+    for (int it = gw; it < (T / 16) * 128; it += NGW) cvt_item_pk(p.x, ws + WS_XB, it, lane);
+    for (int it = gw; it < (TM / 16) * 128; it += NGW) cvt_item_pk(p.mem, ws + WS_MEMB, it, lane);
     float* BU = (float*)(ws + WS_BU);
     for (int c = gw * 64 + lane; c < NU; c += NGW * 64) {
         float v = 0.f;
@@ -340,33 +350,54 @@
     int G, c; const char *xb, *memb, *wint, *wkvt;
     __device__ __forceinline__ bool next(int i, Unit& u) const {
         long L = (long)i * G + c;
-        if (L < 5152) { pg8::tile_map(L, 32, 161, u.pm, u.pn); u.A = xb + (size_t)u.pm * 256 * 8192; u.B = wint + (size_t)u.pn * 256 * 8192; u.nt = 64; u.kind = 0; return true; }
+        if (L < 5152) { pg8::tile_map(L, 32, 161, u.pm, u.pn); u.A = xb + (size_t)u.pm * (128 * PKB); u.B = wint + (size_t)u.pn * (128 * PKB); u.nt = 64; u.kind = 0; return true; }
         L -= 5152;
-        if (L < 32) { u.pm = (int)L / 8; u.pn = (int)L % 8; u.A = memb + (size_t)u.pm * 256 * 8192; u.B = wkvt + (size_t)u.pn * 256 * 8192; u.nt = 64; u.kind = 1; return true; }
-        L -= 32;
-        if (L < 32) { u.pm = (int)L / 4; u.pn = (int)L % 4; u.A = wkvt + (size_t)(2048 + u.pm * 256) * 8192; u.B = memb + (size_t)u.pn * 256 * 8192; u.nt = 64; u.kind = 2; return true; }
+        if (L < 64) { u.pm = (int)L / 16; u.pn = (int)L % 16; u.A = memb + (size_t)u.pm * (128 * PKB); u.B = wkvt + (size_t)u.pn * (128 * PKB); u.nt = 64; u.kind = 1; return true; }
         return false;
     }
 };
 struct EpiP1 {
-    static constexpr bool PERM = true;
-    bf16_t* U; const float* bU; bf16_t* KMEM; bf16_t* VT;
-    __device__ __forceinline__ void operator()(const f32x4 (&acc)[2][2][4][2], const Unit& u, int wr, int wc, int fr, int fq) const {
+    static constexpr bool PERM = true, KEEP = false;
+    bf16_t* U; const float* bU; bf16_t* KMEM; bf16_t* VT; LAS unsigned char* lds;
+    __device__ __forceinline__ void operator()(f32x4 (&acc)[2][2][4][2], const Unit& u, int wr, int wc, int fr, int fq) const {
         asm volatile("" : "+v"(fr), "+v"(fq));
+#if defined(MK_PROBE_EPI_OFF)
+        if (u.kind != 77) return;
+#endif
+        const int row0 = wr * 64 + fr, col0 = wc * 64 + 8 * fq;
+        if (u.kind == 1 && u.pn >= 8) {
+            bf16_t* vb = VT + (size_t)((u.pn - 8) * 256 + col0) * 1024 + u.pm * 256 + row0;
+#pragma unroll
+            for (int ai = 0; ai < 2; ++ai)
+#pragma unroll
+                for (int m = 0; m < 4; ++m)
+#pragma unroll
+                    for (int bj = 0; bj < 2; ++bj)
+#pragma unroll
+                        for (int n = 0; n < 2; ++n)
+#pragma unroll
+                            for (int j = 0; j < 4; j += 2) { const unsigned w = cvt_pk_bf16(acc[ai][bj][m][n][j], acc[ai][bj][m][n][j + 1]);
+                                bf16_t* q = vb + (size_t)(bj * 32 + 4 * n + j) * 1024 + ai * 128 + m * 16;
+                                q[0] = (bf16_t)(w & 0xffffu); q[1024] = (bf16_t)(w >> 16); }
+            return;
+        }
         bf16_t* base; int ldc; const float* bias; int act = 0; float sc = 1.f;
         if (u.kind == 0) { const int c0 = u.pn * 256; base = U + (size_t)u.pm * 256 * NU + c0; ldc = NU; bias = bU + c0; act = act_of(c0); if (c0 < UK) sc = 0.0625f; }
-        else if (u.kind == 1) { base = KMEM + (size_t)u.pm * 256 * 2048 + u.pn * 256; ldc = 2048; bias = nullptr; }
-        else { base = VT + (size_t)u.pm * 256 * 1024 + u.pn * 256; ldc = 1024; bias = nullptr; }
-        const int row0 = wr * 64 + fr, col0 = wc * 32 + 8 * fq;
+        else { base = KMEM + (size_t)u.pm * 256 * 2048 + u.pn * 256; ldc = 2048; bias = nullptr; }
         f32x4 bv[2][2];
 #pragma unroll
         for (int bj = 0; bj < 2; ++bj)
 #pragma unroll
-            for (int n = 0; n < 2; ++n) bv[bj][n] = bias ? *(const f32x4*)(bias + col0 + bj * 128 + 4 * n) : (f32x4){0.f, 0.f, 0.f, 0.f};
+            for (int n = 0; n < 2; ++n) bv[bj][n] = bias ? *(const f32x4*)(bias + col0 + bj * 32 + 4 * n) : (f32x4){0.f, 0.f, 0.f, 0.f};
+        const int wid = wr * 4 + wc, lane = fr + 16 * fq;
+        LAS unsigned char* stg = lds + EPI_OFF + wid * EPI_WAVE_BYTES;
+        LAS unsigned char* wp = stg + fr * 144 + fq * 16;
+        const LAS unsigned char* rp = stg + (lane >> 3) * 144 + (lane & 7) * 16;
+        bf16_t* gp = base + (size_t)(wr * 64 + (lane >> 3)) * ldc + wc * 64 + (lane & 7) * 8;
 #pragma unroll
         for (int ai = 0; ai < 2; ++ai)
 #pragma unroll
-            for (int m = 0; m < 4; ++m) { bf16_t* rowp = base + (size_t)(row0 + ai * 128 + m * 16) * ldc + col0;
+            for (int m = 0; m < 4; ++m) {
 #pragma unroll
                 for (int bj = 0; bj < 2; ++bj) { f32x4 v0 = acc[ai][bj][m][0] + bv[bj][0], v1 = acc[ai][bj][m][1] + bv[bj][1];
                     if (act) {
@@ -374,7 +405,12 @@
                         for (int j = 0; j < 4; ++j) { const float s0 = sigmoidf_(v0[j]), s1 = sigmoidf_(v1[j]); v0[j] = (act == 1) ? s0 : v0[j] * s0; v1[j] = (act == 1) ? s1 : v1[j] * s1; } }
                     v0 = v0 * sc; v1 = v1 * sc;
                     u32x4 w; w.x = cvt_pk_bf16(v0[0], v0[1]); w.y = cvt_pk_bf16(v0[2], v0[3]); w.z = cvt_pk_bf16(v1[0], v1[1]); w.w = cvt_pk_bf16(v1[2], v1[3]);
-                    *(u32x4*)(rowp + bj * 128) = w; } }
+                    *(LAS u32x4*)(wp + bj * 64) = w; }
+                asm volatile("" ::: "memory");
+                const u32x4 o0 = *(const LAS u32x4*)rp, o1 = *(const LAS u32x4*)(rp + 8 * 144);
+                asm volatile("" ::: "memory");
+                bf16_t* g0 = gp + (size_t)(ai * 128 + m * 16) * ldc;
+                __builtin_nontemporal_store(o0, (u32x4*)g0); __builtin_nontemporal_store(o1, (u32x4*)(g0 + (size_t)8 * ldc)); }
     }
 };
 struct SchedQK {
@@ -386,9 +422,9 @@
     }
 };
 struct EpiSC {
-    static constexpr bool PERM = false;
+    static constexpr bool PERM = false, KEEP = false;
     float* SC;
-    __device__ __forceinline__ void operator()(const f32x4 (&acc)[2][2][4][2], const Unit& u, int wr, int wc, int fr, int fq) const {
+    __device__ __forceinline__ void operator()(f32x4 (&acc)[2][2][4][2], const Unit& u, int wr, int wc, int fr, int fq) const {
         asm volatile("" : "+v"(fr), "+v"(fq));
         const float sc = 0.04419417382415922f;
         float* base = SC + (size_t)u.pm * 256 * 1024 + u.pn * 256;
@@ -412,13 +448,14 @@
     }
 };
 struct EpiPV {
-    static constexpr bool PERM = true;
+    static constexpr bool PERM = true, KEEP = false;
     const bf16_t* U; bf16_t* YCX;
-    __device__ __forceinline__ void operator()(const f32x4 (&acc)[2][2][4][2], const Unit& u, int wr, int wc, int fr, int fq) const {
+    __device__ __forceinline__ void operator()(f32x4 (&acc)[2][2][4][2], const Unit& u, int wr, int wc, int fr, int fq) const {
         asm volatile("" : "+v"(fr), "+v"(fq));
         const bf16_t* zb = U + (size_t)u.pm * 256 * NU + UXZ + u.pn * 256;
-        bf16_t* ob = YCX + (size_t)u.pm * 256 * 4096 + 2048 + u.pn * 256;
         const int row0 = wr * 64 + fr, col0 = wc * 32 + 8 * fq;
+        const unsigned lane_off = (unsigned)((fr * 64 + fq * 16) ^ (((fr >> 3) & 1) << 5));
+        unsigned char* ob = (unsigned char*)YCX + (size_t)(32 + 4 * u.pn + (wc >> 1)) * PKB + (wc & 1) * 1024 + lane_off;
 #pragma unroll
         for (int ai = 0; ai < 2; ++ai)
 #pragma unroll
@@ -428,7 +465,7 @@
                     const f32x4 v0 = acc[ai][bj][m][0], v1 = acc[ai][bj][m][1];
                     u32x4 w; w.x = cvt_pk_bf16(v0[0] * bf_lo(z.x), v0[1] * bf_hi(z.x)); w.y = cvt_pk_bf16(v0[2] * bf_lo(z.y), v0[3] * bf_hi(z.y));
                     w.z = cvt_pk_bf16(v1[0] * bf_lo(z.z), v1[1] * bf_hi(z.z)); w.w = cvt_pk_bf16(v1[2] * bf_lo(z.w), v1[3] * bf_hi(z.w));
-                    *(u32x4*)(ob + r * 4096 + col0 + bj * 128) = w; }
+                    *(u32x4*)(ob + ((size_t)(2 * u.pm + ai) * 64 + 2 * bj) * PKB + (size_t)((4 * wr + m) * 2) * 1024) = w; }
                 asm volatile("" ::: "memory"); }
     }
 };
@@ -438,34 +475,41 @@
         const int r = i / 3, br = i - 3 * r;
         if (!pg8::tile_map((long)r * G + c, 32, 16, u.pm, u.pn)) return false;
         u.kind = br;
-        if (br == 0) { u.A = ym + (size_t)u.pm * 256 * 8192; u.B = wpmt + (size_t)u.pn * 256 * 8192; u.nt = 64; }
-        else { u.A = ycx + (size_t)u.pm * 256 * 8192 + (br == 2 ? 4096 : 0); u.B = wpcxt + (size_t)u.pn * 256 * 8192 + (br == 2 ? 4096 : 0); u.nt = 32; }
+        if (br == 0) { u.A = ym + (size_t)u.pm * (128 * PKB); u.B = wpmt + (size_t)u.pn * (128 * PKB); u.nt = 64; }
+        else { u.A = ycx + (size_t)u.pm * (128 * PKB) + (br == 2 ? 32 * PKB : 0); u.B = wpcxt + (size_t)u.pn * (128 * PKB) + (br == 2 ? 32 * PKB : 0); u.nt = 32; }
         return true;
     }
 };
 struct EpiMerge {
-    static constexpr bool PERM = false;
-    const bf16_t* U; float* scr; bf16_t* MERGED;
-    __device__ __forceinline__ void operator()(const f32x4 (&acc)[2][2][4][2], const Unit& u, int wr, int wc, int fr, int fq) const {
+    static constexpr bool PERM = true, KEEP = true;
+    const bf16_t* U; unsigned char* MERGED;
+    __device__ __forceinline__ void operator()(f32x4 (&acc)[2][2][4][2], const Unit& u, int wr, int wc, int fr, int fq) const {
         asm volatile("" : "+v"(fr), "+v"(fq));
         const int br = u.kind;
         const bf16_t* gb = U + (size_t)u.pm * 256 * NU + UG + br * 4096 + u.pn * 256;
-        const size_t ob = (size_t)u.pm * 256 * 4096 + u.pn * 256;
-        const int row0 = wr * 64 + fr, col0 = wc * 32 + 4 * fq;
+        const int row0 = wr * 64 + fr, col0 = wc * 64 + 8 * fq;
+        unsigned char* mb = MERGED + (size_t)(4 * u.pn + wc) * PKB + (unsigned)((fr * 64 + fq * 16) ^ (((fr >> 3) & 1) << 5));
+        const float tiny = 1e-30f;
 #pragma unroll
         for (int ai = 0; ai < 2; ++ai)
 #pragma unroll
             for (int m = 0; m < 4; ++m) { const size_t r = (size_t)(row0 + ai * 128 + m * 16);
 #pragma unroll
-                for (int bj = 0; bj < 2; ++bj)
-#pragma unroll
-                    for (int n = 0; n < 2; ++n) { const int cc = col0 + bj * 128 + n * 16;
-                        const u32x2 g = *(const u32x2*)(gb + r * NU + cc);
-                        f32x4 v = acc[ai][bj][m][n]; v[0] *= bf_lo(g.x); v[1] *= bf_hi(g.x); v[2] *= bf_lo(g.y); v[3] *= bf_hi(g.y);
-                        float* sp = scr + ob + r * 4096 + cc;
-                        if (br != 0) v = v + *(const f32x4*)sp;
-                        if (br != 2) *(f32x4*)sp = v;
-                        else { u32x2 w; w.x = cvt_pk_bf16(v[0], v[1]); w.y = cvt_pk_bf16(v[2], v[3]); *(u32x2*)(MERGED + ob + r * 4096 + cc) = w; } }
+                for (int bj = 0; bj < 2; ++bj) { const int cc = col0 + bj * 32;
+                    const u32x4 g = *(const u32x4*)(gb + r * NU + cc);
+                    float f[8] = {bf_lo(g.x), bf_hi(g.x), bf_lo(g.y), bf_hi(g.y), bf_lo(g.z), bf_hi(g.z), bf_lo(g.w), bf_hi(g.w)};
+                    if (br != 0) {
+#pragma unroll
+                        for (int j = 0; j < 8; ++j) f[j] = fmaxf(f[j], tiny); }
+                    if (br != 2) { const u32x4 g2 = *(const u32x4*)(gb + r * NU + cc + 4096);
+                        const float d[8] = {bf_lo(g2.x), bf_hi(g2.x), bf_lo(g2.y), bf_hi(g2.y), bf_lo(g2.z), bf_hi(g2.z), bf_lo(g2.w), bf_hi(g2.w)};
+#pragma unroll
+                        for (int j = 0; j < 8; ++j) f[j] = f[j] * __builtin_amdgcn_rcpf(fmaxf(d[j], tiny)); }
+                    f32x4 v0 = acc[ai][bj][m][0], v1 = acc[ai][bj][m][1];
+                    v0[0] *= f[0]; v0[1] *= f[1]; v0[2] *= f[2]; v0[3] *= f[3]; v1[0] *= f[4]; v1[1] *= f[5]; v1[2] *= f[6]; v1[3] *= f[7];
+                    if (br != 2) { acc[ai][bj][m][0] = v0; acc[ai][bj][m][1] = v1; }
+                    else { u32x4 w; w.x = cvt_pk_bf16(v0[0], v0[1]); w.y = cvt_pk_bf16(v0[2], v0[3]); w.z = cvt_pk_bf16(v1[0], v1[1]); w.w = cvt_pk_bf16(v1[2], v1[3]);
+                        *(u32x4*)(mb + ((size_t)(2 * u.pm + ai) * 64) * PKB + (size_t)((4 * wr + m) * 2 + bj) * 1024) = w; } }
                 asm volatile("" ::: "memory"); }
     }
 };
@@ -473,16 +517,16 @@
     int G, c; const char *merged, *wot;
     __device__ __forceinline__ bool next(int i, Unit& u) const {
         if (!pg8::tile_map((long)i * G + c, 32, 16, u.pm, u.pn)) return false;
-        u.A = merged + (size_t)u.pm * 256 * 8192; u.B = wot + (size_t)u.pn * 256 * 8192; u.nt = 64; u.kind = 0; return true;
+        u.A = merged + (size_t)u.pm * (128 * PKB); u.B = wot + (size_t)u.pn * (128 * PKB); u.nt = 64; u.kind = 0; return true;
     }
 };
 struct EpiOut {
-    static constexpr bool PERM = false;
+    static constexpr bool PERM = true, KEEP = false;
     const float* x; float* out;
-    __device__ __forceinline__ void operator()(const f32x4 (&acc)[2][2][4][2], const Unit& u, int wr, int wc, int fr, int fq) const {
+    __device__ __forceinline__ void operator()(f32x4 (&acc)[2][2][4][2], const Unit& u, int wr, int wc, int fr, int fq) const {
         asm volatile("" : "+v"(fr), "+v"(fq));
         const size_t ob = (size_t)u.pm * 256 * 4096 + u.pn * 256;
-        const int row0 = wr * 64 + fr, col0 = wc * 32 + 4 * fq;
+        const int row0 = wr * 64 + fr, col0 = wc * 64 + 8 * fq;
 #pragma unroll
         for (int ai = 0; ai < 2; ++ai)
 #pragma unroll
@@ -490,7 +534,7 @@
 #pragma unroll
                 for (int bj = 0; bj < 2; ++bj)
 #pragma unroll
-                    for (int n = 0; n < 2; ++n) { const size_t o = ob + r * 4096 + col0 + bj * 128 + n * 16;
+                    for (int n = 0; n < 2; ++n) { const size_t o = ob + r * 4096 + col0 + bj * 32 + n * 4;
                         const f32x4 xv = *(const f32x4*)(x + o);
                         *(f32x4*)(out + o) = xv * DN_ALPHA + acc[ai][bj][m][n]; }
                 asm volatile("" ::: "memory"); }
@@ -524,7 +568,7 @@
 #pragma unroll
         for (int j = 0; j < 4; ++j) ow[j] = cvt_pk_bf16(bf_lo(cbw[j]) * accv[2 * j] * bf_lo(czw[j]), bf_hi(cbw[j]) * accv[2 * j + 1] * bf_hi(czw[j]));
         o.x = ow[0]; o.y = ow[1]; o.z = ow[2]; o.w = ow[3];
-        *(u32x4*)(YCX + (size_t)t * 4096 + c) = o;
+        *(u32x4*)((unsigned char*)YCX + pk_off(t, c, 64)) = o;
     }
 }
 __device__ __forceinline__ void softmax_phase(const Params& p, int gw, int NGW, int lane) {
@@ -561,7 +605,7 @@
 #pragma unroll
         for (int j = 0; j < 4; ++j) ow[j] = cvt_pk_bf16(v[2 * j] * rstd * wv[2 * j] * g[2 * j], v[2 * j + 1] * rstd * wv[2 * j + 1] * g[2 * j + 1]);
         o.x = ow[0]; o.y = ow[1]; o.z = ow[2]; o.w = ow[3];
-        *(u32x4*)(YM + (size_t)t * 4096 + c) = o;
+        *(u32x4*)((unsigned char*)YM + pk_off(t, c, 64)) = o;
     }
 }
 __device__ __forceinline__ void ln_phase(const Params& p, int gw, int NGW, int lane) {
@@ -766,49 +810,53 @@
     const int gw = vcu * NWAVES + wave, NGW = G * NWAVES;
     unsigned char* ws = p.ws;
     unsigned* ctl = (unsigned*)(ws + WS_CTL);
-    for (int u = tid; u < (LDS_BYTES - LDSCTL_OFF) / 4; u += NWAVES * 64) ((LAS unsigned*)(lds + LDSCTL_OFF))[u] = 0u;
+    for (int u = tid; u < 1024 / 4; u += NWAVES * 64) ((LAS unsigned*)(lds + LDSCTL_OFF))[u] = 0u;
     __syncthreads();
     const bool one_launch = (p.ph_lo == 0 && p.ph_hi >= 8);
     XcdBarrier bar; bar.bar = ctl + CW_BAR; bar.x = 0; bar.st = nullptr;
     if (one_launch) bar = xcd_barrier_post(ctl + CW_BAR, MISC + 8);
     const int lo = p.ph_lo, hi = p.ph_hi;
 #define IN(k) (lo <= (k) && (k) < hi)
+#ifndef MK_DUP
+#define MK_DUP -1
+#endif
+#define REP(k) for (int rep_ = 0; rep_ < ((MK_DUP) == (k) ? 2 : 1); ++rep_)
 #define GRID_BAR() do { if (one_launch) xcd_barrier(bar); } while (0)
 
-    if (IN(0)) { p0_prologue(p, lds, gw, NGW, wave, lane); GRID_BAR(); }
+    if (IN(0)) { REP(0) p0_prologue(p, lds, gw, NGW, wave, lane); GRID_BAR(); }
     if (IN(1)) {
         SchedP1 S{G, bx, (const char*)(ws + WS_XB), (const char*)(ws + WS_MEMB), (const char*)(ws + WS_WINT), (const char*)(ws + WS_WKVT)};
-        EpiP1 E{(bf16_t*)(ws + WS_U), (const float*)(ws + WS_BU), (bf16_t*)(ws + WS_KMEM), (bf16_t*)(ws + WS_VT)};
-        pg8::gemm_phase<EpiP1, SchedP1, true, true>(lds, 8192, 8192, S, E);
+        EpiP1 E{(bf16_t*)(ws + WS_U), (const float*)(ws + WS_BU), (bf16_t*)(ws + WS_KMEM), (bf16_t*)(ws + WS_VT), lds};
+        REP(1) pg8::gemm_phase<EpiP1, SchedP1, true, true, true, true>(lds, 64 * 16384, 64 * 16384, S, E);
         GRID_BAR();
     }
     if (IN(2)) {
         { SchedQK S{G, bx, (const char*)(ws + WS_U), (const char*)(ws + WS_KMEM)}; EpiSC E{(float*)(ws + WS_SC)};
-          pg8::gemm_phase<EpiSC, SchedQK, true, true>(lds, NU * 2, 4096, S, E); }
-        conv_phase(p, vcu * (NWAVES * 64) + tid, G * NWAVES * 64);
+          REP(2) pg8::gemm_phase<EpiSC, SchedQK, true, true, false, false>(lds, NU * 2, 4096, S, E); }
+        REP(8) conv_phase(p, vcu * (NWAVES * 64) + tid, G * NWAVES * 64);
         __syncthreads();
         #if defined(MK_NAIVE_MLSTM)
         for (int unit = bx; unit < 256; unit += G) mlstm_naive(p, lds, unit, wave, lane);
 #else
-        for (int unit = bx; unit < 256; unit += G) mlstm_unit(p, lds, unit, wave, lane, tid);
+        REP(9) for (int unit = bx; unit < 256; unit += G) mlstm_unit(p, lds, unit, wave, lane, tid);
 #endif
         GRID_BAR();
     }
-    if (IN(3)) { softmax_phase(p, gw, NGW, lane); ym_phase(p, gw, NGW, lane); GRID_BAR(); }
+    if (IN(3)) { REP(3) softmax_phase(p, gw, NGW, lane); REP(10) ym_phase(p, gw, NGW, lane); GRID_BAR(); }
     if (IN(4)) {
         SchedPV S{G, bx, (const char*)(ws + WS_PB), (const char*)(ws + WS_VT)}; EpiPV E{(const bf16_t*)(ws + WS_U), (bf16_t*)(ws + WS_YCX)};
-        pg8::gemm_phase<EpiPV, SchedPV, true, true>(lds, 2048, 2048, S, E);
+        REP(4) pg8::gemm_phase<EpiPV, SchedPV, true, true, false, false>(lds, 2048, 2048, S, E);
         GRID_BAR();
     }
     if (IN(5)) {
         SchedMerge S{G, bx, (const char*)(ws + WS_YM), (const char*)(ws + WS_YCX), (const char*)(ws + WS_WPMT), (const char*)(ws + WS_WPCXT)};
-        EpiMerge E{(const bf16_t*)(ws + WS_U), p.out, (bf16_t*)(ws + WS_MERGED)};
-        pg8::gemm_phase<EpiMerge, SchedMerge, true, true>(lds, 8192, 8192, S, E);
+        EpiMerge E{(const bf16_t*)(ws + WS_U), ws + WS_MERGED};
+        REP(5) pg8::gemm_phase<EpiMerge, SchedMerge, true, true, true, true>(lds, 64 * 16384, 64 * 16384, S, E);
         GRID_BAR();
     }
     if (IN(6)) {
         SchedOut S{G, bx, (const char*)(ws + WS_MERGED), (const char*)(ws + WS_WOT)}; EpiOut E{p.x, p.out};
-        pg8::gemm_phase<EpiOut, SchedOut, true, true>(lds, 8192, 8192, S, E);
+        REP(6) pg8::gemm_phase<EpiOut, SchedOut, true, true, true, true>(lds, 64 * 16384, 64 * 16384, S, E);
         GRID_BAR();
     }
     if (IN(7)) ln_phase(p, gw, NGW, lane);
```

After: 3.978 ms. Within noise of the previous version (-1.5%).
